# Performance work log

Measured on AMD Instinct MI355X. Metric: run time of the kernel, lower is better.

The kernel has to match this reference:

```python
"""One inference step of a hybrid diffusion / flow-matching backbone (DEPTH = 2 layers).

Trunk (shared by both request groups, same parameter arrays):
  layer 0 (even): adaLN-modulated RMSNorm -> ONE combined input projection feeding two parallel
                  head groups: [A] grouped-query attention (8 q heads / 2 kv heads, hd 128, per-head
                  RMS-normalised q/k, 2-D axial rotary on latent tokens, 128-query blocks) and
                  [B] bidirectional HGRN2 (8 heads, state 128x128, lower-bounded forget gates, chunkwise)
                  -> concat -> ONE output projection -> gated residal add;
                  adaLN-modulated RMSNorm -> squared-ReLU MLP (4*D) -> gated residual add
  layer 1 (odd):  adaLN-modulated RMSNorm -> [C] multi-scale centred pooling mixer (windows 2/4/8/16 on
                  four channel groups, minus identity, per-group linear, per-channel scale) -> gated
                  residual; then the squared-ReLU MLP sub-layer
  final RMSNorm.
Context tokens are modulated by c_ctx and read only context tokens; latent tokens are modulated by c
and read latent + cached context (attention: one softmax over latent keys + context keys; HGRN2:
each direction's latent scan starts from that direction's final context state; pooling: latent only).

Inputs:
  x_prompt        (BATCH, SEQ, D_MODEL)             context tokens of new requests (group i)
  x_sample        (DEC_BATCH, DEC_SEQ, D_MODEL)     noisy latent grid tokens (group ii), GRID_W = 64
  cache_k         (DEC_BATCH, N_AB, PAST_LEN, N_KV_HEADS, HEAD_DIM)  cached context keys (q/k-normed, no rotary)
  cache_v         (DEC_BATCH, N_AB, PAST_LEN, N_KV_HEADS, HEAD_DIM)  cached context values
  state_hgrn_fwd  (DEC_BATCH, N_AB, HG_HEADS, HG_DK, HG_DV)   final forward context scan state
  state_hgrn_bwd  (DEC_BATCH, N_AB, HG_HEADS, HG_DK, HG_DV)   final backward context scan state
  c               (DEC_BATCH, D_MODEL)  conditioning vectors;  c_ctx (D_MODEL,) learned context modulation
  (N_AB = (DEPTH+1)//2 = number of even layers) followed by the weights.
Output tuple:
  (y_prompt (BATCH, SEQ, D_MODEL), y_sample (DEC_BATCH, DEC_SEQ, D_MODEL),
   new_k (BATCH, N_AB, SEQ, N_KV_HEADS, HEAD_DIM), new_v (same),
   new_s_fwd (BATCH, N_AB, HG_HEADS, HG_DK, HG_DV), new_s_bwd (same))
"""
import jax, jax.numpy as jnp
from jax import lax

D_MODEL = 2048
BATCH = 16
SEQ = 256
DEPTH = 2
DEC_BATCH = 2
DEC_SEQ = 1024
PAST_LEN = 256

GRID_W = 64
HEAD_DIM = 128
N_Q_HEADS = 8
N_KV_HEADS = 2
Q_PER_KV = N_Q_HEADS // N_KV_HEADS
ATT_WIDTH = N_Q_HEADS * HEAD_DIM
KV_WIDTH = N_KV_HEADS * HEAD_DIM
HG_HEADS = 8
HG_DK = 128
HG_DV = 128
HG_KW = HG_HEADS * HG_DK
HG_VW = HG_HEADS * HG_DV
IN_AB = ATT_WIDTH + 2 * KV_WIDTH + 3 * HG_KW + 2 * HG_VW
MIX_WIDTH = ATT_WIDTH + HG_VW
N_AB_LAYERS = (DEPTH + 1) // 2
N_C_LAYERS = DEPTH // 2
POOL_WINDOWS = (2, 4, 8, 16)
POOL_GROUP = D_MODEL // len(POOL_WINDOWS)
D_FF = 4 * D_MODEL
Q_BLOCK = 128
HG_CHUNK = 16
ROPE_THETA = 10000.0
ROPE_HALF = HEAD_DIM // 2
EPS = 1e-6
N_MOD = 6


def rmsnorm(x, gain):
    xf = x.astype(jnp.float32)
    y = xf * lax.rsqrt(jnp.mean(xf * xf, axis=-1, keepdims=True) + EPS)
    return (y * gain.astype(jnp.float32)).astype(x.dtype)


def adaln_params(cvec, w_ada_l, b_ada_l):
    m = jax.nn.silu(cvec) @ w_ada_l + b_ada_l
    return jnp.split(m[:, None, :], N_MOD, axis=-1)


def modulate(x, gain, shift, scale):
    return rmsnorm(x, gain) * (1 + scale) + shift


def axial_rope(x):
    T = x.shape[1]
    rows = T // GRID_W
    row = jnp.repeat(jnp.arange(rows), GRID_W).astype(jnp.float32)
    col = jnp.tile(jnp.arange(GRID_W), rows).astype(jnp.float32)
    inv = ROPE_THETA ** (-jnp.arange(0, ROPE_HALF, 2, dtype=jnp.float32) / ROPE_HALF)
    ar = row[:, None] * inv
    ac = col[:, None] * inv
    ang = jnp.concatenate([ar, ar, ac, ac], axis=-1)
    bshape = (1, T) + (1,) * (x.ndim - 3) + (HEAD_DIM,)
    cos = jnp.cos(ang).reshape(bshape)
    sin = jnp.sin(ang).reshape(bshape)
    xf = x.astype(jnp.float32)
    a, b, c, d = jnp.split(xf, 4, axis=-1)
    rot = jnp.concatenate([-b, a, -d, c], axis=-1)
    return (xf * cos + rot * sin).astype(x.dtype)


def attend(q, k, v):
    B, Tq = q.shape[0], q.shape[1]
    nb = Tq // Q_BLOCK
    qb = jnp.moveaxis(q.reshape(B, nb, Q_BLOCK, N_KV_HEADS, Q_PER_KV, HEAD_DIM), 1, 0)
    scale = HEAD_DIM ** -0.5

    def one_block(qblk):
        s = jnp.einsum('bqhgd,bkhd->bhgqk', qblk, k).astype(jnp.float32) * scale
        p = jax.nn.softmax(s, axis=-1)
        return jnp.einsum('bhgqk,bkhd->bqhgd', p.astype(v.dtype), v)

    out = lax.map(one_block, qb)
    return jnp.moveaxis(out, 0, 1).reshape(B, Tq, ATT_WIDTH)


def hgrn_scan(q, logf, k, i, s0):
    B, T, H, _ = q.shape
    N = T // HG_CHUNK
    r = lambda a: a.reshape(B, N, HG_CHUNK, H, a.shape[-1])
    q, logf, k, i = r(q), r(logf), r(k), r(i)
    b = jnp.cumsum(logf, axis=2)
    mask = jnp.tril(jnp.ones((HG_CHUNK, HG_CHUNK), dtype=bool))
    diff = b[:, :, :, None] - b[:, :, None]
    decay = jnp.exp(jnp.where(mask[None, None, :, :, None, None], diff, -jnp.inf))
    att = jnp.einsum('bnthd,bnshd,bntshd->bnhts', q, k, decay)
    o = jnp.einsum('bnhts,bnshe->bnthe', att, i)
    b_last = b[:, :, -1]
    dS = jnp.einsum('bnshd,bnshe->bnhde', k * jnp.exp(b_last[:, :, None] - b), i)
    a = jnp.exp(b_last)

    def step(S, xs):
        a_n, dS_n = xs
        return a_n[..., None] * S + dS_n, S

    s_fin, s_starts = lax.scan(step, s0, (jnp.swapaxes(a, 0, 1), jnp.swapaxes(dS, 0, 1)))
    s_starts = jnp.swapaxes(s_starts, 0, 1)
    o = o + jnp.einsum('bnthd,bnhde->bnthe', q * jnp.exp(b), s_starts)
    return o.reshape(B, T, H, i.shape[-1]), s_fin


def mixer_ab(h, w_in, w_out, q_gain, k_gain, o_gain, lb, ctx_k=None, ctx_v=None, s0_f=None, s0_b=None):
    B, T, _ = h.shape
    latent = ctx_k is not None
    sizes = [ATT_WIDTH, KV_WIDTH, KV_WIDTH, HG_KW, HG_KW, HG_KW, HG_VW, HG_VW]
    pts, acc = [], 0
    for s in sizes[:-1]:
        acc += s
        pts.append(acc)
    q, k, v, hq, zf, zb, hi, hg = jnp.split(h @ w_in, pts, axis=-1)
    q = rmsnorm(q.reshape(B, T, N_KV_HEADS, Q_PER_KV, HEAD_DIM), q_gain)
    k = rmsnorm(k.reshape(B, T, N_KV_HEADS, HEAD_DIM), k_gain)
    v = v.reshape(B, T, N_KV_HEADS, HEAD_DIM)
    new_k, new_v = k, v
    if latent:
        q = axial_rope(q)
        k = jnp.concatenate([axial_rope(k), ctx_k.astype(k.dtype)], axis=1)
        v = jnp.concatenate([v, ctx_v.astype(v.dtype)], axis=1)
    att = attend(q, k, v)
    kshape = (B, T, HG_HEADS, HG_DK)
    hq = jax.nn.silu(hq.astype(jnp.float32)).reshape(kshape)
    f_f = lb[0] + (1 - lb[0]) * jax.nn.sigmoid(zf.astype(jnp.float32).reshape(kshape))
    f_b = lb[1] + (1 - lb[1]) * jax.nn.sigmoid(zb.astype(jnp.float32).reshape(kshape))
    iv = hi.astype(jnp.float32).reshape(B, T, HG_HEADS, HG_DV)
    if s0_f is None:
        s0_f = jnp.zeros((B, HG_HEADS, HG_DK, HG_DV), jnp.float32)
        s0_b = jnp.zeros((B, HG_HEADS, HG_DK, HG_DV), jnp.float32)
    o_f, s_f = hgrn_scan(hq, jnp.log(f_f), 1 - f_f, iv, s0_f.astype(jnp.float32))
    fl = lambda a: a[:, ::-1]
    o_b, s_b = hgrn_scan(fl(hq), fl(jnp.log(f_b)), fl(1 - f_b), fl(iv), s0_b.astype(jnp.float32))
    o = o_f + fl(o_b)
    o = rmsnorm(o, o_gain).reshape(B, T, HG_VW) * jax.nn.silu(hg.astype(jnp.float32))
    out = jnp.concatenate([att, o.astype(att.dtype)], axis=-1) @ w_out
    return out, (new_k, new_v, s_f.astype(h.dtype), s_b.astype(h.dtype))


def pool_mixer(h, w_pool_l, scale_l):
    B, T, _ = h.shape
    hf = h.astype(jnp.float32)
    cs = jnp.concatenate([jnp.zeros((B, 1, D_MODEL), jnp.float32), jnp.cumsum(hf, axis=1)], axis=1)
    t = jnp.arange(T)
    outs = []
    for g, w in enumerate(POOL_WINDOWS):
        lo_c, hi_c = g * POOL_GROUP, (g + 1) * POOL_GROUP
        lo = jnp.clip(t - w // 2, 0, T)
        hi = jnp.clip(t + w - w // 2, 0, T)
        csg = cs[:, :, lo_c:hi_c]
        mean = (csg[:, hi] - csg[:, lo]) / (hi - lo).astype(jnp.float32)[None, :, None]
        pooled = (mean - hf[:, :, lo_c:hi_c]).astype(h.dtype)
        outs.append(pooled @ w_pool_l[g])
    return jnp.concatenate(outs, axis=-1) * scale_l


def mlp(h, w1, w2):
    return jnp.square(jax.nn.relu(h @ w1)) @ w2


def setup_inputs(seed: int = 0) -> dict:
    key = jax.random.key(seed)
    ks = jax.random.split(key, 24)
    f32 = jnp.float32
    nrm = lambda k, shape, s=1.0: jax.random.normal(k, shape, f32) * s
    return {
        "x_prompt": nrm(ks[0], (BATCH, SEQ, D_MODEL)),
        "x_sample": nrm(ks[1], (DEC_BATCH, DEC_SEQ, D_MODEL)),
        "cache_k": nrm(ks[2], (DEC_BATCH, N_AB_LAYERS, PAST_LEN, N_KV_HEADS, HEAD_DIM)),
        "cache_v": nrm(ks[3], (DEC_BATCH, N_AB_LAYERS, PAST_LEN, N_KV_HEADS, HEAD_DIM)),
        "state_hgrn_fwd": nrm(ks[4], (DEC_BATCH, N_AB_LAYERS, HG_HEADS, HG_DK, HG_DV), 0.5),
        "state_hgrn_bwd": nrm(ks[5], (DEC_BATCH, N_AB_LAYERS, HG_HEADS, HG_DK, HG_DV), 0.5),
        "c": nrm(ks[6], (DEC_BATCH, D_MODEL)),
        "c_ctx": nrm(ks[7], (D_MODEL,)),
        "w_ada": nrm(ks[8], (DEPTH, D_MODEL, N_MOD * D_MODEL), 0.5 * D_MODEL ** -0.5),
        "b_ada": nrm(ks[9], (DEPTH, N_MOD * D_MODEL), 0.01),
        "norm_mix": 1.0 + nrm(ks[10], (DEPTH, D_MODEL), 0.02),
        "norm_mlp": 1.0 + nrm(ks[11], (DEPTH, D_MODEL), 0.02),
        "w_in_ab": nrm(ks[12], (N_AB_LAYERS, D_MODEL, IN_AB), D_MODEL ** -0.5),
        "w_out_ab": nrm(ks[13], (N_AB_LAYERS, MIX_WIDTH, D_MODEL), MIX_WIDTH ** -0.5),
        "q_norm": 1.0 + nrm(ks[14], (N_AB_LAYERS, HEAD_DIM), 0.02),
        "k_norm": 1.0 + nrm(ks[15], (N_AB_LAYERS, HEAD_DIM), 0.02),
        "hg_norm": 1.0 + nrm(ks[16], (N_AB_LAYERS, HG_DV), 0.02),
        "lb_raw": nrm(ks[17], (2, DEPTH + 1, HG_KW), 0.5),
        "w_pool": nrm(ks[18], (N_C_LAYERS, len(POOL_WINDOWS), POOL_GROUP, POOL_GROUP), POOL_GROUP ** -0.5),
        "pool_scale": 1.0 + nrm(ks[19], (N_C_LAYERS, D_MODEL), 0.1),
        "w_mlp_in": nrm(ks[20], (DEPTH, D_MODEL, D_FF), D_MODEL ** -0.5),
        "w_mlp_out": nrm(ks[21], (DEPTH, D_FF, D_MODEL), D_FF ** -0.5),
        "final_norm": 1.0 + nrm(ks[22], (D_MODEL,), 0.02),
    }


def reference(x_prompt, x_sample, cache_k, cache_v, state_hgrn_fwd, state_hgrn_bwd, c, c_ctx,
              w_ada, b_ada, norm_mix, norm_mlp, w_in_ab, w_out_ab, q_norm, k_norm, hg_norm, lb_raw,
              w_pool, pool_scale, w_mlp_in, w_mlp_out, final_norm):
    lb_all = jnp.cumsum(jax.nn.softmax(lb_raw.astype(jnp.float32), axis=1), axis=1)

    def run_stream(x, cvec, ctx):
        states = []
        for l in range(DEPTH):
            sh1, sc1, g1, sh2, sc2, g2 = adaln_params(cvec, w_ada[l], b_ada[l])
            h = modulate(x, norm_mix[l], sh1, sc1)
            j = l // 2
            if l % 2 == 0:
                lb_l = lb_all[:, l].reshape(2, HG_HEADS, HG_DK)
                if ctx is None:
                    mix, st = mixer_ab(h, w_in_ab[j], w_out_ab[j], q_norm[j], k_norm[j], hg_norm[j], lb_l)
                else:
                    mix, st = mixer_ab(h, w_in_ab[j], w_out_ab[j], q_norm[j], k_norm[j], hg_norm[j], lb_l,
                                       ctx_k=ctx[0][:, j], ctx_v=ctx[1][:, j],
                                       s0_f=ctx[2][:, j], s0_b=ctx[3][:, j])
                states.append(st)
            else:
                mix = pool_mixer(h, w_pool[j], pool_scale[j])
            x = x + g1 * mix
            h = modulate(x, norm_mlp[l], sh2, sc2)
            x = x + g2 * mlp(h, w_mlp_in[l], w_mlp_out[l])
        return rmsnorm(x, final_norm), states

    y_prompt, st_p = run_stream(x_prompt, c_ctx[None, :], None)
    y_sample, _ = run_stream(x_sample, c, (cache_k, cache_v, state_hgrn_fwd, state_hgrn_bwd))

    new_k = jnp.stack([s[0] for s in st_p], axis=1)
    new_v = jnp.stack([s[1] for s in st_p], axis=1)
    new_s_fwd = jnp.stack([s[2] for s in st_p], axis=1)
    new_s_bwd = jnp.stack([s[3] for s in st_p], axis=1)
    return (y_prompt, y_sample, new_k, new_v, new_s_fwd, new_s_bwd)
```

## Files before the change

### kernel.hip

```cpp
#include <hip/hip_runtime.h>
#include <hip/hip_bf16.h>
#include <cstdio>
#include <cstdint>

#ifndef MK_PER_PHASE
#define MK_PER_PHASE 0
#endif

#ifndef REP_PHASE
#define REP_PHASE -1
#endif
constexpr int DM = 2048, NTOK_P = 4096, NTOK_S = 2048, NTOK = 6144, SEQ_P = 256, SEQ_S = 1024, NB_P = 16, NB_S = 2, PAST = 256;
constexpr int IN_AB = 6656, DFF = 8192, NMODC = 12288;
constexpr int C_Q = 0, C_K = 1024, C_V = 1280, C_HQ = 1536, C_ZF = 2560, C_ZB = 3584, C_HI = 4608, C_HG = 5632;
constexpr float EPS = 1e-6f;

#define GAS __attribute__((address_space(1)))
#define LAS __attribute__((address_space(3)))
typedef unsigned short bf16_t;
typedef short bf16x8 __attribute__((ext_vector_type(8)));
typedef short s16x4 __attribute__((ext_vector_type(4)));
typedef float f32x4 __attribute__((ext_vector_type(4)));
typedef float f32x2 __attribute__((ext_vector_type(2)));
typedef float f32x16 __attribute__((ext_vector_type(16)));
typedef unsigned u32x4 __attribute__((ext_vector_type(4)));
typedef unsigned u32x2 __attribute__((ext_vector_type(2)));
typedef __bf16 bf16x2_t __attribute__((ext_vector_type(2)));
typedef GAS unsigned gu32;

__device__ __forceinline__ unsigned cvtpk(float lo, float hi) { f32x2 v = {lo, hi}; bf16x2_t b = __builtin_convertvector(v, bf16x2_t); return __builtin_bit_cast(unsigned, b); }
__device__ __forceinline__ float bf2f(unsigned short u) { return __uint_as_float(((unsigned)u) << 16); }
__device__ __forceinline__ float bflo(unsigned u) { return __uint_as_float(u << 16); }
__device__ __forceinline__ float bfhi(unsigned u) { return __uint_as_float(u & 0xffff0000u); }
__device__ __forceinline__ float siluf(float x) { return x / (1.f + __expf(-x)); }
__device__ __forceinline__ float wave_sum(float v) {
#pragma unroll
    for (int o = 1; o < 64; o <<= 1) v += __shfl_xor(v, o);
    return v;
}
__device__ __forceinline__ float half_sum(float v) {
#pragma unroll
    for (int o = 1; o < 32; o <<= 1) v += __shfl_xor(v, o);
    return v;
}

namespace pg8 {
#define PG8_LAS __attribute__((address_space(3)))
constexpr int BM = 256, BK = 64, HALF = 128, HTB = HALF * BK * 2, STAGE_BYTES = 8 * HTB, NXCD = 8, WGM = 8;
__host__ __device__ __forceinline__ int lds_byte(int r, int c) { const int st = (r >> 4) * 2 + (c >> 5), rr = r & 15, cc = c & 31, ob = rr * 64 + cc * 2; return st * 1024 + (ob ^ (((ob >> 9) & 1) << 5)); }
__host__ __device__ __forceinline__ void stage_rc(int b, int& R, int& C) { const int st = b / 1024, sb = b % 1024, swz = sb ^ (((sb >> 9) & 1) << 5); R = (st >> 1) * 16 + swz / 64; C = (st & 1) * 32 + (swz % 64) / 2; }
__host__ __device__ __forceinline__ int perm32(int rho) { const int n = rho >> 4, i = rho & 15; return 8 * (i >> 2) + 4 * n + (i & 3); }

struct Unit { int pm, pn; };
struct Gemm { const bf16_t* A; const bf16_t* Bt; int M, N, K, lda, ldb, apn_shift, apn_mul; };

struct StaticOrder {
    int nM, nN, nwg, G, c;
    __host__ __device__ void init(int M, int N, int G_, int c_) { nM = M / BM; nN = N / BM; nwg = nM * nN; G = G_; c = c_; }
    __host__ __device__ bool next(int i, Unit& u) const {
        const long L = (long)i * G + c; if (L >= nwg) return false;
        int wgid = (int)L; { const int q = nwg / NXCD, r = nwg % NXCD, xcd = wgid % NXCD, off = wgid / NXCD; wgid = (xcd < r ? xcd * (q + 1) : r * (q + 1) + (xcd - r) * q) + off; }
        const int nig = WGM * nN, gid = wgid / nig, fm = gid * WGM, gsz = (nM - fm) < WGM ? (nM - fm) : WGM;
        u.pm = fm + ((wgid % nig) % gsz); u.pn = (wgid % nig) / gsz; return true;
    }
};

template <class Epi, bool ALIGN_EPI = true>
__device__ __forceinline__ void gemm_phase(PG8_LAS unsigned char* lds, const Gemm g, const StaticOrder& S, const Epi& E) {
    const int tid = threadIdx.x, wid = __builtin_amdgcn_readfirstlane(tid >> 6), lane = tid & 63, wr = wid >> 2, wc = wid & 3, fr = lane & 15, fq = lane >> 4;
    const int K = g.K, nt = K / BK;
    unsigned voffA[2], voffB[2];
#pragma unroll
    for (int i = 0; i < 2; ++i) { int R, C; stage_rc(tid * 16 + i * 8192, R, C); const int Rb = Epi::PERM ? ((R & ~31) + perm32(R & 31)) : R;
        voffA[i] = (unsigned)(R * g.lda + C) * 2u; voffB[i] = (unsigned)(Rb * g.ldb + C) * 2u; }
    const size_t kstep = (size_t)(BK * 2);
    const size_t hstepA = (size_t)HALF * g.lda * 2, hstepB = (size_t)HALF * g.ldb * 2;
    const size_t tstepA = 2 * hstepA, tstepB = 2 * hstepB;
    const unsigned ldsw = (unsigned)wid * 1024u;
    const int aoff = lds_byte(wr * 64 + fr, fq * 8), boff = lds_byte(wc * 32 + fr, fq * 8);
#define PG8_SA(b, h) (((b) * 2 + (h)) * HTB)
#define PG8_SB(b, h) ((4 + (b) * 2 + (h)) * HTB)
#define PG8_STAGE(bufoff, gbase, voff) do { _Pragma("unroll") for (int _i = 0; _i < 2; ++_i) \
        __builtin_amdgcn_global_load_lds((const unsigned*)((const char*)(gbase) + (voff)[_i]), (PG8_LAS unsigned*)(lds + (bufoff) + ldsw + _i * 8192), 16, 0, 0); } while (0)
#define PG8_LDA(dst, b, h) do { _Pragma("unroll") for (int m = 0; m < 4; ++m) _Pragma("unroll") for (int k = 0; k < 2; ++k) dst[m][k] = *(const PG8_LAS bf16x8*)(lds + PG8_SA(b, h) + aoff + m * 2048 + k * 1024); } while (0)
#define PG8_LDB(dst, b, h) do { _Pragma("unroll") for (int n = 0; n < 2; ++n) _Pragma("unroll") for (int k = 0; k < 2; ++k) dst[n][k] = *(const PG8_LAS bf16x8*)(lds + PG8_SB(b, h) + boff + n * 2048 + k * 1024); } while (0)
#define PG8_MMA(ai, bj, At, Bt) do { __builtin_amdgcn_s_setprio(1); _Pragma("unroll") for (int m = 0; m < 4; ++m) _Pragma("unroll") for (int n = 0; n < 2; ++n) _Pragma("unroll") for (int k = 0; k < 2; ++k) \
        acc[ai][bj][m][n] = __builtin_amdgcn_mfma_f32_16x16x32_bf16(Bt[n][k], At[m][k], acc[ai][bj][m][n], 0, 0, 0); __builtin_amdgcn_s_setprio(0); } while (0)
#define PG8_WAIT_V(n) asm volatile("s_waitcnt vmcnt(" #n ")" ::: "memory")
#define PG8_WAIT_L(n) asm volatile("s_waitcnt lgkmcnt(" #n ")" ::: "memory")
#define PG8_BAR __builtin_amdgcn_s_barrier()
#define PG8_SCHED __builtin_amdgcn_sched_barrier(0)
#define PG8_AOFF(u) ((size_t)(((u).pn >> g.apn_shift) * g.apn_mul) * 2)
    Unit cur, nxt; int ui = 0;
    if (!S.next(0, cur)) return;
    f32x4 acc[2][2][4][2];
#pragma unroll
    for (int a = 0; a < 2; ++a)
#pragma unroll
        for (int b = 0; b < 2; ++b)
#pragma unroll
            for (int m = 0; m < 4; ++m)
#pragma unroll
                for (int n = 0; n < 2; ++n) acc[a][b][m][n] = (f32x4){0.f, 0.f, 0.f, 0.f};
    bf16x8 At[4][2], B0[2][2], B1[2][2];
    const char* cA = (const char*)g.A + (size_t)cur.pm * tstepA + PG8_AOFF(cur); const char* cB = (const char*)g.Bt + (size_t)cur.pn * tstepB;
    {
        PG8_STAGE(PG8_SB(0, 0), cB, voffB); PG8_STAGE(PG8_SB(0, 1), cB + hstepB, voffB); PG8_STAGE(PG8_SA(0, 0), cA, voffA); PG8_STAGE(PG8_SA(0, 1), cA + hstepA, voffA);
        if (wr == 1) PG8_BAR;
        PG8_WAIT_V(2); PG8_BAR;
        PG8_STAGE(PG8_SB(1, 0), cB + kstep, voffB); PG8_STAGE(PG8_SA(1, 0), cA + kstep, voffA); PG8_STAGE(PG8_SB(1, 1), cB + hstepB + kstep, voffB);
        PG8_WAIT_V(6); PG8_BAR;
    }
    for (;;) {
        const bool has_next = S.next(ui + 1, nxt);
        const char* nA = has_next ? (const char*)g.A + (size_t)nxt.pm * tstepA + PG8_AOFF(nxt) : cA; const char* nB = has_next ? (const char*)g.Bt + (size_t)nxt.pn * tstepB : cB;
        for (int t = 0; t < nt; t += 2) {
            const bool last = (t == nt - 2);
            const char* a1 = cA + (size_t)(t + 1) * kstep;
            const char* a2 = last ? nA : cA + (size_t)(t + 2) * kstep; const char* b2 = last ? nB : cB + (size_t)(t + 2) * kstep;
            const char* a3 = a2 + kstep; const char* b3 = b2 + kstep;
            PG8_LDB(B0, 0, 0); PG8_LDB(B1, 0, 1); PG8_SCHED; PG8_LDA(At, 0, 0); PG8_STAGE(PG8_SA(1, 1), a1 + hstepA, voffA);
            PG8_WAIT_V(8); PG8_WAIT_L(0); PG8_BAR; PG8_MMA(0, 0, At, B0); PG8_MMA(0, 1, At, B1); PG8_BAR; PG8_SCHED;
            PG8_LDA(At, 0, 1); PG8_STAGE(PG8_SB(0, 0), b2, voffB); PG8_STAGE(PG8_SB(0, 1), b2 + hstepB, voffB); PG8_STAGE(PG8_SA(0, 0), a2, voffA);
            PG8_WAIT_V(8); PG8_WAIT_L(0); PG8_BAR; PG8_MMA(1, 0, At, B0); PG8_MMA(1, 1, At, B1); PG8_BAR; PG8_SCHED;
            PG8_LDB(B0, 1, 0); PG8_LDB(B1, 1, 1); PG8_SCHED; PG8_LDA(At, 1, 0); PG8_STAGE(PG8_SA(0, 1), a2 + hstepA, voffA);
            PG8_WAIT_V(8); PG8_WAIT_L(0); PG8_BAR; PG8_MMA(0, 0, At, B0); PG8_MMA(0, 1, At, B1); PG8_BAR; PG8_SCHED;
            PG8_LDA(At, 1, 1); PG8_STAGE(PG8_SB(1, 0), b3, voffB); PG8_STAGE(PG8_SB(1, 1), b3 + hstepB, voffB); PG8_STAGE(PG8_SA(1, 0), a3, voffA);
            PG8_WAIT_V(8); PG8_WAIT_L(0); PG8_BAR; PG8_MMA(1, 0, At, B0); PG8_MMA(1, 1, At, B1); PG8_BAR; PG8_SCHED;
        }
        if constexpr (ALIGN_EPI) { if (wr == 0) PG8_BAR; }
        E(acc, cur, wr, wc, fr, fq);
        if (!has_next) break;
#pragma unroll
        for (int a = 0; a < 2; ++a)
#pragma unroll
            for (int b = 0; b < 2; ++b)
#pragma unroll
                for (int m = 0; m < 4; ++m)
#pragma unroll
                    for (int n = 0; n < 2; ++n) acc[a][b][m][n] = (f32x4){0.f, 0.f, 0.f, 0.f};
        cur = nxt; cA = nA; cB = nB; ++ui;
        if constexpr (ALIGN_EPI) { if (wr == 1) PG8_BAR; }
    }
    PG8_WAIT_V(0);
    if constexpr (!ALIGN_EPI) { if (wr == 0) PG8_BAR; }
    PG8_BAR;
#undef PG8_SA
#undef PG8_SB
#undef PG8_STAGE
#undef PG8_LDA
#undef PG8_LDB
#undef PG8_MMA
#undef PG8_WAIT_V
#undef PG8_WAIT_L
#undef PG8_BAR
#undef PG8_SCHED
#undef PG8_AOFF
}
}

constexpr size_t MiB = 1u << 20;
constexpr size_t WS_CTL = 0, CTL_ZERO_BYTES = 384 * 1024;
constexpr size_t WS_ROWSS = 64 * 1024;
constexpr size_t WS_SW = 160 * 1024;
constexpr size_t WS_MOD = 1 * MiB;
constexpr size_t WS_WIN = 2 * MiB;
constexpr size_t WS_WOUT = 28 * MiB;
constexpr size_t WS_WPOOL = 36 * MiB;
constexpr size_t WS_WM1 = 38 * MiB;
constexpr size_t WS_WM2 = 102 * MiB;
constexpr size_t WS_H = 166 * MiB;
constexpr size_t WS_ZB = 190 * MiB;
constexpr size_t WS_LF = 268 * MiB;
constexpr size_t WS_QN = 316 * MiB;
constexpr size_t WS_KP = 328 * MiB;
constexpr size_t WS_VP = 330 * MiB;
constexpr size_t WS_KS = 332 * MiB;
constexpr size_t WS_VS = 334 * MiB;
constexpr size_t WS_OF = 336 * MiB;
constexpr size_t WS_OB = 360 * MiB;
constexpr size_t WS_A2 = 384 * MiB;
constexpr size_t WS_XA = 408 * MiB;
constexpr size_t WS_U = 456 * MiB;
constexpr size_t WS_END = 552 * MiB;
constexpr int CW_BAR = 1024;

constexpr int RING_BYTES = 131072, LDSCTL_OFF = RING_BYTES, MISC_OFF = LDSCTL_OFF + 320, LDS_BYTES = 147456;
constexpr int NWAVES = 8;

#define RLX_AGENT __ATOMIC_RELAXED, __HIP_MEMORY_SCOPE_AGENT
#define LDS_WAIT() asm volatile("s_waitcnt lgkmcnt(0)" ::: "memory")
#define VM_WAIT() asm volatile("s_waitcnt vmcnt(0)" ::: "memory")

#define XB_TMO      128
#define XB_XCNT(j)  (256  + 64 * (j))
#define XB_XSUB(j)  (1280 + 64 * (j))
#define XB_XGEN(j)  (2304 + 64 * (j))
#define XB_TOP      3328
#define XB_TOPGEN   3392
#define XCD_BAR_WORDS 3456
#define XB_SPIN_CAP (1u << 18)
__device__ __forceinline__ unsigned xb_ld(unsigned* p)              { return __hip_atomic_load(p, __ATOMIC_RELAXED, __HIP_MEMORY_SCOPE_AGENT); }
__device__ __forceinline__ unsigned xb_add(unsigned* p, unsigned v) { return __hip_atomic_fetch_add(p, v, __ATOMIC_RELAXED, __HIP_MEMORY_SCOPE_AGENT); }
__device__ __forceinline__ unsigned xb_xcc_id() { return (unsigned)__builtin_amdgcn_s_getreg((3 << 11) | 20) & 0xFu; }
#define XB_SPIN(cond, bar) do { unsigned _sp = 0; while (cond) { __builtin_amdgcn_s_sleep(1); \
    if ((++_sp & 255u) == 0u) { if (xb_ld(&(bar)[XB_TMO])) break; if (_sp > XB_SPIN_CAP) { atomicAdd(&(bar)[XB_TMO], 1u); break; } } } } while (0)
struct XcdBarrier { unsigned* bar; unsigned x; volatile LAS unsigned* st; };
__device__ __forceinline__ XcdBarrier xcd_barrier_post(unsigned* bar, volatile LAS unsigned* st) {
    XcdBarrier b; b.bar = bar; b.x = xb_xcc_id(); b.st = st;
    if (threadIdx.x == 0) (void)xb_add(&bar[XB_XCNT(b.x)], 1u);
    return b;
}
__device__ __forceinline__ void xcd_barrier_complete(unsigned* bar, unsigned x, unsigned& nloc, unsigned& nx) {
    const unsigned G = gridDim.x * gridDim.y * gridDim.z;
    unsigned sum, cnt, mine, sp = 0u;
    for (;;) {
        sum = 0u; cnt = 0u; mine = 0u;
#pragma unroll
        for (unsigned j = 0; j < 16; ++j) { const unsigned c = xb_ld(&bar[XB_XCNT(j)]); sum += c; cnt += (c > 0u) ? 1u : 0u; mine = (j == x) ? c : mine; }
        if (sum == G) break;
        __builtin_amdgcn_s_sleep(1);
        if ((++sp & 255u) == 0u) { if (xb_ld(&bar[XB_TMO])) break; if (sp > XB_SPIN_CAP) { atomicAdd(&bar[XB_TMO], 1u); break; } }
    }
    nloc = mine > 0u ? mine : 1u; nx = cnt > 0u ? cnt : 1u;
}
__device__ __forceinline__ void xcd_barrier(const XcdBarrier& b) {
    asm volatile("s_waitcnt vmcnt(0)" ::: "memory");
    __syncthreads();
    if (threadIdx.x == 0) {
        unsigned* bar = b.bar;
        __builtin_amdgcn_s_waitcnt(0);
        unsigned nloc = b.st[0], nx = b.st[1];
        if (nloc == 0u) { xcd_barrier_complete(bar, b.x, nloc, nx); b.st[0] = nloc; b.st[1] = nx; }
        const unsigned old = xb_add(&bar[XB_XSUB(b.x)], 1u);
        const unsigned gen = old / nloc;
        if (old + 1u == (gen + 1u) * nloc) {
            __builtin_amdgcn_fence(__ATOMIC_RELEASE, "agent");
            asm volatile("s_waitcnt vmcnt(0)" ::: "memory");
            const unsigned og = xb_add(&bar[XB_TOP], 1u);
            const unsigned tg = og / nx;
            if (og + 1u == (tg + 1u) * nx) xb_add(&bar[XB_TOPGEN], 1u);
            else XB_SPIN(xb_ld(&bar[XB_TOPGEN]) == tg, bar);
            __builtin_amdgcn_fence(__ATOMIC_ACQUIRE, "agent");
            xb_add(&bar[XB_XGEN(b.x)], 1u);
            asm volatile("s_waitcnt vmcnt(0)" ::: "memory");
        } else {
            XB_SPIN(xb_ld(&bar[XB_XGEN(b.x)]) == gen, bar);
            __builtin_amdgcn_fence(__ATOMIC_ACQUIRE, "agent");
            asm volatile("s_waitcnt vmcnt(0)" ::: "memory");
        }
    }
    __syncthreads();
}

struct Args { const float* in[23]; float* out; unsigned char* ws; int ph_lo, ph_hi; };

__device__ __forceinline__ int cvec_of_row(int row) { return row < NTOK_P ? 0 : 1 + ((row - NTOK_P) >> 10); }
__device__ __forceinline__ const float* xin_row(const Args& a, int row) { return row < NTOK_P ? a.in[0] + (size_t)row * DM : a.in[1] + (size_t)(row - NTOK_P) * DM; }

struct EpiIn {
    static constexpr bool PERM = true;
    bf16_t* ZB; float* LF; const float* lb_raw;
    __device__ __forceinline__ void operator()(const f32x4 (&acc)[2][2][4][2], const pg8::Unit& u, int wr, int wc, int fr, int fq) const {
        const int row0 = u.pm * 256 + wr * 64 + fr, colt = u.pn * 256, cl = wc * 32 + 8 * fq;
        if (colt >= C_ZF && colt < C_HI) {
#pragma unroll
            for (int bj = 0; bj < 2; ++bj) {
                const int c2 = colt + bj * 128 + cl - C_ZF, dir = c2 >> 10, ch = c2 & 1023;
                float lb[8];
#pragma unroll
                for (int e = 0; e < 8; ++e) { const float x0 = lb_raw[dir * 3072 + ch + e], x1 = lb_raw[dir * 3072 + 1024 + ch + e], x2 = lb_raw[dir * 3072 + 2048 + ch + e];
                    lb[e] = 1.f / (1.f + __expf(x1 - x0) + __expf(x2 - x0)); }
#pragma unroll
                for (int ai = 0; ai < 2; ++ai)
#pragma unroll
                    for (int m = 0; m < 4; ++m) {
                        float* dst = LF + (size_t)(row0 + ai * 128 + m * 16) * 2048 + c2;
                        f32x4 o[2];
#pragma unroll
                        for (int n = 0; n < 2; ++n)
#pragma unroll
                            for (int e = 0; e < 4; ++e) { const float z = acc[ai][bj][m][n][e], sg = 1.f / (1.f + __expf(-z)), l = lb[n * 4 + e]; o[n][e] = __logf(l + (1.f - l) * sg); }
                        *(f32x4*)dst = o[0]; *(f32x4*)(dst + 4) = o[1];
                    }
            }
        } else {
            const bool act = (colt >= C_HQ && colt < C_ZF) || colt >= C_HG;
#pragma unroll
            for (int ai = 0; ai < 2; ++ai)
#pragma unroll
                for (int m = 0; m < 4; ++m) {
                    bf16_t* rowp = ZB + (size_t)(row0 + ai * 128 + m * 16) * IN_AB + colt + cl;
#pragma unroll
                    for (int bj = 0; bj < 2; ++bj) { f32x4 v0 = acc[ai][bj][m][0], v1 = acc[ai][bj][m][1];
                        if (act) {
#pragma unroll
                            for (int e = 0; e < 4; ++e) { v0[e] = siluf(v0[e]); v1[e] = siluf(v1[e]); } }
                        u32x4 w; w.x = cvtpk(v0[0], v0[1]); w.y = cvtpk(v0[2], v0[3]); w.z = cvtpk(v1[0], v1[1]); w.w = cvtpk(v1[2], v1[3]);
                        *(u32x4*)(rowp + bj * 128) = w; }
                }
        }
    }
};
struct EpiRes {
    static constexpr bool PERM = false;
    const float* baseP; const float* baseS; float* out; const float* gate; const float* pscale;
    bf16_t* XG; const float* ngain; const float* nsc;
    float* rowss;
    __device__ __forceinline__ void operator()(const f32x4 (&acc)[2][2][4][2], const pg8::Unit& u, int wr, int wc, int fr, int fq) const {
        const int col0 = u.pn * 256 + wc * 32 + 4 * fq;
        const int cv = u.pm < 16 ? 0 : 1 + ((u.pm - 16) >> 2);
        const float* gp = gate + (size_t)cv * 2 * NMODC;
        const float* bp = u.pm < 16 ? baseP + (size_t)u.pm * 256 * DM : baseS + (size_t)(u.pm - 16) * 256 * DM;
        float* op = out + (size_t)u.pm * 256 * DM;
        float ss[2][4];
#pragma unroll
        for (int ai = 0; ai < 2; ++ai)
#pragma unroll
            for (int m = 0; m < 4; ++m) ss[ai][m] = 0.f;
#pragma unroll
        for (int bj = 0; bj < 2; ++bj)
#pragma unroll
            for (int n = 0; n < 2; ++n) {
                const int col = col0 + bj * 128 + n * 16;
                f32x4 g4 = *(const f32x4*)(gp + col);
                if (pscale) g4 = g4 * *(const f32x4*)(pscale + col);
                f32x4 gm = {0.f, 0.f, 0.f, 0.f};
                if (XG) gm = *(const f32x4*)(ngain + col) * (*(const f32x4*)(nsc + (size_t)cv * 2 * NMODC + col) + 1.f);
#pragma unroll
                for (int ai = 0; ai < 2; ++ai)
#pragma unroll
                    for (int m = 0; m < 4; ++m) { const size_t off = (size_t)(ai * 128 + wr * 64 + m * 16 + fr) * DM + col;
                        const f32x4 b = *(const f32x4*)(bp + off); const f32x4 x = b + g4 * acc[ai][bj][m][n]; *(f32x4*)(op + off) = x;
                        ss[ai][m] += (x.x * x.x + x.y * x.y) + (x.z * x.z + x.w * x.w);
                        if (XG) { const f32x4 y = x * gm; u32x2 w; w.x = cvtpk(y.x, y.y); w.y = cvtpk(y.z, y.w); *(u32x2*)(XG + (size_t)u.pm * 256 * DM + off) = w; } }
            }
#pragma unroll
        for (int ai = 0; ai < 2; ++ai)
#pragma unroll
            for (int m = 0; m < 4; ++m) { float s = ss[ai][m]; s += __shfl_xor(s, 16); s += __shfl_xor(s, 32);
                if (fq == 0) atomicAdd(rowss + u.pm * 256 + ai * 128 + wr * 64 + m * 16 + fr, s); }
    }
};
struct EpiRelu2 {
    static constexpr bool PERM = true;
    bf16_t* U; const float* rowss; const float* sW;
    __device__ __forceinline__ void operator()(const f32x4 (&acc)[2][2][4][2], const pg8::Unit& u, int wr, int wc, int fr, int fq) const {
        const int row0 = u.pm * 256 + wr * 64 + fr, col0 = u.pn * 256 + wc * 32 + 8 * fq;
        const int cv = u.pm < 16 ? 0 : 1 + ((u.pm - 16) >> 2);
        f32x4 sw[2][2];
#pragma unroll
        for (int bj = 0; bj < 2; ++bj)
#pragma unroll
            for (int n = 0; n < 2; ++n) sw[bj][n] = *(const f32x4*)(sW + (size_t)cv * DFF + col0 + bj * 128 + 4 * n);
#pragma unroll
        for (int ai = 0; ai < 2; ++ai)
#pragma unroll
            for (int m = 0; m < 4; ++m) { const int row = row0 + ai * 128 + m * 16; bf16_t* rowp = U + (size_t)row * DFF + col0;
                const float rs = rsqrtf(rowss[row] * (1.f / DM) + EPS);
#pragma unroll
                for (int bj = 0; bj < 2; ++bj) { f32x4 v0 = acc[ai][bj][m][0] * rs + sw[bj][0], v1 = acc[ai][bj][m][1] * rs + sw[bj][1];
#pragma unroll
                    for (int e = 0; e < 4; ++e) { const float a = fmaxf(v0[e], 0.f), b = fmaxf(v1[e], 0.f); v0[e] = a * a; v1[e] = b * b; }
                    u32x4 w; w.x = cvtpk(v0[0], v0[1]); w.y = cvtpk(v0[2], v0[3]); w.z = cvtpk(v1[0], v1[1]); w.w = cvtpk(v1[2], v1[3]);
                    *(u32x4*)(rowp + bj * 128) = w; } }
    }
};

__device__ __forceinline__ void p0_transpose_item(const float* W, int K, int N, bf16_t* WT, int row_off, LAS float* scr, int item, int lane, const float* shp = nullptr, float* sWp = nullptr) {
    const int nblk = N / 32, kb = item / nblk, nb = item % nblk, k0 = 64 * kb, n0 = 32 * nb;
#pragma unroll 8
    for (int i = 0; i < 32; ++i) { const int kk = 2 * i + (lane >> 5); scr[kk * 33 + (lane & 31)] = W[(size_t)(k0 + kk) * N + n0 + (lane & 31)]; }
    LDS_WAIT(); asm volatile("" ::: "memory");
    if (shp) {
        const float h0 = shp[k0 + lane], h1 = shp[2 * NMODC + k0 + lane], h2 = shp[4 * NMODC + k0 + lane];
        float s0 = 0.f, s1 = 0.f, s2 = 0.f; const int n = lane & 31;
#pragma unroll 4
        for (int k = 0; k < 64; ++k) { const float w = scr[k * 33 + n];
            s0 += w * __builtin_bit_cast(float, __builtin_amdgcn_readlane(__builtin_bit_cast(int, h0), k));
            s1 += w * __builtin_bit_cast(float, __builtin_amdgcn_readlane(__builtin_bit_cast(int, h1), k));
            s2 += w * __builtin_bit_cast(float, __builtin_amdgcn_readlane(__builtin_bit_cast(int, h2), k)); }
        if (lane < 32) { atomicAdd(sWp + n0 + n, s0); atomicAdd(sWp + DFF + n0 + n, s1); atomicAdd(sWp + 2 * DFF + n0 + n, s2); }
    }
    const int c = lane & 7;
#pragma unroll
    for (int j = 0; j < 4; ++j) { const int n = (lane >> 3) + 8 * j; const LAS float* s = scr + (8 * c) * 33 + n;
        u32x4 o; o.x = cvtpk(s[0 * 33], s[1 * 33]); o.y = cvtpk(s[2 * 33], s[3 * 33]); o.z = cvtpk(s[4 * 33], s[5 * 33]); o.w = cvtpk(s[6 * 33], s[7 * 33]);
        *(u32x4*)(WT + (size_t)(row_off + n0 + n) * K + k0 + 8 * c) = o; }
    LDS_WAIT(); asm volatile("" ::: "memory");
}
__device__ __forceinline__ void p0_ada_item(const Args& a, LAS unsigned char* lds, int wi, int tid) {
    LAS float* sc = (LAS float*)lds;
    LAS float* red = (LAS float*)(lds + 24576);
    const int l = wi >> 7, col0 = 96 * (wi & 127);
    for (int i = tid; i < 3 * 2048; i += 512) { const int v = i >> 11, k = i & 2047; const float x = v == 0 ? a.in[7][k] : a.in[6][(v - 1) * 2048 + k]; sc[i] = siluf(x); }
    __syncthreads();
    const int c4 = tid % 24, r = tid / 24;
    if (r < 21) {
        f32x4 a0 = {0.f, 0.f, 0.f, 0.f}, a1 = a0, a2 = a0;
        const float* wp = a.in[8] + (size_t)l * 2048 * NMODC + col0 + 4 * c4;
#pragma unroll 4
        for (int k = r; k < 2048; k += 21) { const f32x4 w = *(const f32x4*)(wp + (size_t)k * NMODC); a0 += w * sc[k]; a1 += w * sc[2048 + k]; a2 += w * sc[4096 + k]; }
        LAS float* rp = red + (r * 24 + c4) * 12;
        *(LAS f32x4*)rp = a0; *(LAS f32x4*)(rp + 4) = a1; *(LAS f32x4*)(rp + 8) = a2;
    }
    __syncthreads();
    if (tid < 288) { const int v = tid / 96, c = tid % 96; float s = 0.f;
        for (int rr = 0; rr < 21; ++rr) s += red[(rr * 24 + (c >> 2)) * 12 + v * 4 + (c & 3)];
        float* mod = (float*)(a.ws + WS_MOD);
        mod[(size_t)v * 2 * NMODC + l * NMODC + col0 + c] = s + a.in[9][l * NMODC + col0 + c]; }
    __syncthreads();
}

constexpr int I_IN = 32 * 208, I_OUT = 32 * 64, I_POOL = 8 * 16, I_M1 = 32 * 256, I_M2 = 128 * 64;
constexpr int R_IN = 0, R_OUT = R_IN + I_IN, R_M1_0 = R_OUT + I_OUT, R_M2_0 = R_M1_0 + I_M1, R_POOL = R_M2_0 + I_M2, R_M1_1 = R_POOL + 4 * I_POOL, R_M2_1 = R_M1_1 + I_M1, R_END = R_M2_1 + I_M2;
__device__ __forceinline__ void transpose_dispatch(const Args& a, int it, LAS float* scr, int lane) {
    unsigned char* ws = a.ws;
    const float* MOD = (const float*)(ws + WS_MOD); float* SW = (float*)(ws + WS_SW);
    if (it < R_OUT) { p0_transpose_item(a.in[12], 2048, IN_AB, (bf16_t*)(ws + WS_WIN), 0, scr, it - R_IN, lane); return; }
    if (it < R_M1_0) { p0_transpose_item(a.in[13], 2048, 2048, (bf16_t*)(ws + WS_WOUT), 0, scr, it - R_OUT, lane); return; }
    if (it < R_M2_0) { p0_transpose_item(a.in[20], 2048, DFF, (bf16_t*)(ws + WS_WM1), 0, scr, it - R_M1_0, lane, MOD + 3 * 2048, SW); return; }
    if (it < R_POOL) { p0_transpose_item(a.in[21], DFF, 2048, (bf16_t*)(ws + WS_WM2), 0, scr, it - R_M2_0, lane); return; }
    if (it < R_M1_1) { const int r = it - R_POOL, g = r / I_POOL; p0_transpose_item(a.in[18] + (size_t)g * 512 * 512, 512, 512, (bf16_t*)(ws + WS_WPOOL), g * 512, scr, r % I_POOL, lane); return; }
    if (it < R_M2_1) { p0_transpose_item(a.in[20] + (size_t)2048 * DFF, 2048, DFF, (bf16_t*)(ws + WS_WM1) + (size_t)DFF * 2048, 0, scr, it - R_M1_1, lane, MOD + NMODC + 3 * 2048, SW + 3 * DFF); return; }
    p0_transpose_item(a.in[21] + (size_t)DFF * 2048, DFF, 2048, (bf16_t*)(ws + WS_WM2) + (size_t)2048 * DFF, 0, scr, it - R_M2_1, lane);
}
__device__ __forceinline__ void bg_transposes(const Args& a, LAS unsigned char* lds, int lo, int hi, int w, int nw, int wave, int lane) {
    LAS float* scr = (LAS float*)(lds + wave * 16384);
    for (int it = lo + w; it < hi; it += nw) transpose_dispatch(a, it, scr, lane);
}

__device__ __forceinline__ void norm_rows_bf16(const Args& a, const float* xa  , const float* gain, int layer, int soff, bf16_t* H, int gw, int ngw, int lane) {
    const float* mod = (const float*)(a.ws + WS_MOD);
    for (int row = gw; row < NTOK; row += ngw) {
        const float* xr = xa ? xa + (size_t)row * DM : xin_row(a, row);
        const float* mp = mod + (size_t)cvec_of_row(row) * 2 * NMODC + layer * NMODC + soff;
        f32x4 v[8]; float ss = 0.f;
#pragma unroll
        for (int j = 0; j < 8; ++j) { v[j] = *(const f32x4*)(xr + 4 * (lane + 64 * j)); ss += v[j].x * v[j].x + v[j].y * v[j].y + v[j].z * v[j].z + v[j].w * v[j].w; }
        const float rstd = rsqrtf(wave_sum(ss) * (1.f / DM) + EPS);
#pragma unroll
        for (int j = 0; j < 8; ++j) { const int c = 4 * (lane + 64 * j);
            const f32x4 g = *(const f32x4*)(gain + c), sh = *(const f32x4*)(mp + c), sc = *(const f32x4*)(mp + 2048 + c);
            const f32x4 y = v[j] * rstd * g * (sc + 1.f) + sh;
            u32x2 w; w.x = cvtpk(y.x, y.y); w.y = cvtpk(y.z, y.w);
            *(u32x2*)(H + (size_t)row * DM + c) = w; }
    }
}
__device__ __forceinline__ void norm_rows_f32(const Args& a, const float* xa, const float* gain, int layer, int soff  , float* O, int gw, int ngw, int lane) {
    const float* mod = (const float*)(a.ws + WS_MOD);
    for (int row = gw; row < NTOK; row += ngw) {
        const float* xr = xa + (size_t)row * DM;
        const float* mp = mod + (size_t)cvec_of_row(row) * 2 * NMODC + layer * NMODC + (soff < 0 ? 0 : soff);
        f32x4 v[8]; float ss = 0.f;
#pragma unroll
        for (int j = 0; j < 8; ++j) { v[j] = *(const f32x4*)(xr + 4 * (lane + 64 * j)); ss += v[j].x * v[j].x + v[j].y * v[j].y + v[j].z * v[j].z + v[j].w * v[j].w; }
        const float rstd = rsqrtf(wave_sum(ss) * (1.f / DM) + EPS);
#pragma unroll
        for (int j = 0; j < 8; ++j) { const int c = 4 * (lane + 64 * j);
            const f32x4 g = *(const f32x4*)(gain + c);
            f32x4 y = v[j] * rstd * g;
            if (soff >= 0) { const f32x4 sh = *(const f32x4*)(mp + c), sc = *(const f32x4*)(mp + 2048 + c); y = y * (sc + 1.f) + sh; }
            *(f32x4*)(O + (size_t)row * DM + c) = y; }
    }
}
template <int HW> __device__ __forceinline__ void pool_out(const LAS float* T, bf16_t* P, int row0, int t0, int Tseq, int cb, int tid) {
    const int cq = tid & 63, tgp = tid >> 6;
#pragma unroll
    for (int j = 0; j < 8; ++j) { const int tl = tgp * 8 + j, t = t0 + tl;
        f32x4 s = {0.f, 0.f, 0.f, 0.f};
#pragma unroll
        for (int d = -HW; d < HW; ++d) { const int u = t + d; const f32x4 v = *(const LAS f32x4*)(T + (tl + 8 + d) * 256 + cq * 4); if (u >= 0 && u < Tseq) s += v; }
        const int lo = max(t - HW, 0), hi = min(t + HW, Tseq);
        const f32x4 x = *(const LAS f32x4*)(T + (tl + 8) * 256 + cq * 4);
        const f32x4 y = s * (1.f / (float)(hi - lo)) - x;
        u32x2 w; w.x = cvtpk(y.x, y.y); w.y = cvtpk(y.z, y.w);
        *(u32x2*)(P + (size_t)(row0 + tl) * DM + cb * 256 + cq * 4) = w; }
}
__device__ __forceinline__ void pool_phase(const Args& a, LAS unsigned char* lds, const float* XA, const float* rowss, bf16_t* P, int bx, int G, int tid) {
    LAS float* T = (LAS float*)lds;
    const float* MOD = (const float*)(a.ws + WS_MOD);
    const int lane = tid & 63, wave = tid >> 6;
    for (int item = bx; item < 768; item += G) {
        const int tt = item >> 3, cb = item & 7, g = cb >> 1, row0 = tt * 64;
        int s0, Tseq;
        if (row0 < NTOK_P) { s0 = row0 & ~255; Tseq = SEQ_P; } else { s0 = NTOK_P + ((row0 - NTOK_P) & ~1023); Tseq = SEQ_S; }
        const int t0 = row0 - s0, c = cb * 256 + lane * 4;
        const float* mp = MOD + (size_t)cvec_of_row(row0) * 2 * NMODC + NMODC;
        const f32x4 gmul = *(const f32x4*)(a.in[10] + 2048 + c) * (*(const f32x4*)(mp + 2048 + c) + 1.f), sh = *(const f32x4*)(mp + c);
        for (int rr = wave; rr < 80; rr += 8) { const int t = t0 - 8 + rr;
            if (t >= 0 && t < Tseq) { const int row = s0 + t; const float rstd = rsqrtf(rowss[row] * (1.f / DM) + EPS);
                const f32x4 x = *(const f32x4*)(XA + (size_t)row * DM + c);
                *(LAS f32x4*)(T + rr * 256 + lane * 4) = x * rstd * gmul + sh; } }
        __syncthreads();
        switch (g) { case 0: pool_out<1>(T, P, row0, t0, Tseq, cb, tid); break; case 1: pool_out<2>(T, P, row0, t0, Tseq, cb, tid); break;
                     case 2: pool_out<4>(T, P, row0, t0, Tseq, cb, tid); break; default: pool_out<8>(T, P, row0, t0, Tseq, cb, tid); break; }
        __syncthreads();
    }
}
__device__ __forceinline__ void final_rows(const float* XA, const float* rowss, const float* gain, float* O, int gw, int ngw, int lane) {
    for (int row = gw; row < NTOK; row += ngw) { const float rstd = rsqrtf(rowss[row] * (1.f / DM) + EPS);
#pragma unroll
        for (int j = 0; j < 8; ++j) { const int c = 4 * (lane + 64 * j);
            *(f32x4*)(O + (size_t)row * DM + c) = *(const f32x4*)(XA + (size_t)row * DM + c) * rstd * *(const f32x4*)(gain + c); } }
}

__device__ __forceinline__ void post_token(const Args& a, int row, int lane) {
    const bf16_t* ZB = (const bf16_t*)(a.ws + WS_ZB);
    bf16_t* QN = (bf16_t*)(a.ws + WS_QN);
    const bool samp = row >= NTOK_P;
    const int bb = samp ? (row - NTOK_P) >> 10 : row >> 8, t = samp ? (row - NTOK_P) & 1023 : row & 255;
    const int e0 = (lane & 31) * 4, hsel = lane >> 5;
    const int sect = e0 >> 5;
    float cs[4], sn[4];
    if (samp) {
        const float pos = (float)((sect < 2) ? (t >> 6) : (t & 63));
#pragma unroll
        for (int i = 0; i < 4; ++i) { const int j = (e0 + i) & 31; const float inv = exp2f(-(float)j * 0.41524101186092033f); const float ang = pos * inv; cs[i] = __cosf(ang); sn[i] = __sinf(ang); }
    }
#pragma unroll
    for (int p = 0; p < 6; ++p) {
        const int col = p * 256 + lane * 4;
        const u32x2 raw = *(const u32x2*)(ZB + (size_t)row * IN_AB + col);
        float y[4] = {bflo(raw.x), bfhi(raw.x), bflo(raw.y), bfhi(raw.y)};
        if (p < 5) {
            const float ss = half_sum(y[0] * y[0] + y[1] * y[1] + y[2] * y[2] + y[3] * y[3]);
            const float rstd = rsqrtf(ss * (1.f / 128.f) + EPS);
            const f32x4 g = *(const f32x4*)((p < 4 ? a.in[14] : a.in[15]) + e0);
            y[0] *= rstd * g.x; y[1] *= rstd * g.y; y[2] *= rstd * g.z; y[3] *= rstd * g.w;
        }
        if (!samp && p >= 4) {
            float* o = a.out + (p == 4 ? 12582912 : 13631488) + (size_t)row * 256 + lane * 4;
            *(f32x4*)o = (f32x4){y[0], y[1], y[2], y[3]};
        }
        if (samp && p < 5) {
#pragma unroll
            for (int i = 0; i < 4; ++i) { const float py = __shfl_xor(y[i], 8); const float rot = (sect & 1) ? py : -py; y[i] = y[i] * cs[i] + rot * sn[i]; }
        }
        u32x2 w; w.x = cvtpk(y[0], y[1]); w.y = cvtpk(y[2], y[3]);
        if (p < 4) *(u32x2*)(QN + (size_t)row * 1024 + col) = w;
        else {
            bf16_t* dst;
            if (samp) dst = (bf16_t*)(a.ws + (p == 4 ? WS_KS : WS_VS)) + ((size_t)(bb * 2 + hsel) * 1280 + t) * 128 + e0;
            else      dst = (bf16_t*)(a.ws + (p == 4 ? WS_KP : WS_VP)) + ((size_t)(bb * 2 + hsel) * 256 + t) * 128 + e0;
            *(u32x2*)dst = w;
        }
    }
}
__device__ __forceinline__ void cache_item(const Args& a, int item, int lane) {
    const int which = item >> 9, b = (item >> 8) & 1, t = item & 255, hsel = lane >> 5, e0 = (lane & 31) * 4;
    const f32x4 v = *(const f32x4*)(a.in[2 + which] + ((size_t)(b * 256 + t) * 2 + hsel) * 128 + e0);
    bf16_t* dst = (bf16_t*)(a.ws + (which == 0 ? WS_KS : WS_VS)) + ((size_t)(b * 2 + hsel) * 1280 + 1024 + t) * 128 + e0;
    u32x2 w; w.x = cvtpk(v.x, v.y); w.y = cvtpk(v.z, v.w);
    *(u32x2*)dst = w;
}
__device__ __forceinline__ void combine_token(const Args& a, int row, int lane) {
    const float* OF = (const float*)(a.ws + WS_OF); const float* OB = (const float*)(a.ws + WS_OB);
    const bf16_t* ZB = (const bf16_t*)(a.ws + WS_ZB); bf16_t* A2 = (bf16_t*)(a.ws + WS_A2);
    const int e0 = (lane & 31) * 4;
    const f32x4 g = *(const f32x4*)(a.in[16] + e0);
#pragma unroll
    for (int p = 0; p < 4; ++p) {
        const int col = p * 256 + lane * 4;
        const f32x4 o = *(const f32x4*)(OF + (size_t)row * 1024 + col) + *(const f32x4*)(OB + (size_t)row * 1024 + col);
        const float ss = half_sum(o.x * o.x + o.y * o.y + o.z * o.z + o.w * o.w);
        const float rstd = rsqrtf(ss * (1.f / 128.f) + EPS);
        const u32x2 raw = *(const u32x2*)(ZB + (size_t)row * IN_AB + C_HG + col);
        const f32x4 y = o * rstd * g * (f32x4){bflo(raw.x), bfhi(raw.x), bflo(raw.y), bfhi(raw.y)};
        u32x2 w; w.x = cvtpk(y.x, y.y); w.y = cvtpk(y.z, y.w);
        *(u32x2*)(A2 + (size_t)row * DM + 1024 + col) = w;
    }
}

constexpr int HG_ROW = 136, HG_TROW = 40;
constexpr int HG_QI = 0, HG_KI = 32 * HG_ROW * 2, HG_QS = 2 * 32 * HG_ROW * 2, HG_KST = 3 * 32 * HG_ROW * 2, HG_IT = HG_KST + 128 * HG_TROW * 2, HG_A = HG_IT + 128 * HG_TROW * 2, HG_GT = HG_A + 512, HG_SEQ_BYTES = HG_GT + 4096;
static_assert(HG_SEQ_BYTES % 16 == 0 && 2 * HG_SEQ_BYTES <= RING_BYTES, "hgrn lds");
__device__ __forceinline__ int crow(int r, int hi) { return (r & 3) + 8 * (r >> 2) + 4 * hi; }
__device__ __forceinline__ int kpos(int k) { const int kp = k & 15; return (k & 16) + (((kp >> 2) & 1) << 3) + ((kp >> 3) << 2) + (kp & 3); }
#define MFMA32(a, b, c) __builtin_amdgcn_mfma_f32_32x32x16_bf16((a), (b), (c), 0, 0, 0)
__device__ __forceinline__ bf16x8 pack8(const f32x16& x, int s) {
    u32x4 p; p.x = cvtpk(x[8 * s], x[8 * s + 1]); p.y = cvtpk(x[8 * s + 2], x[8 * s + 3]); p.z = cvtpk(x[8 * s + 4], x[8 * s + 5]); p.w = cvtpk(x[8 * s + 6], x[8 * s + 7]);
    return __builtin_bit_cast(bf16x8, p);
}
__device__ __forceinline__ void hgrn_task(const Args& a, LAS unsigned char* lds0, int task, int tid) {
    const bool samp = task < 16;
    const int bb = samp ? task >> 3 : (task - 16) >> 3, hh = task & 7;
    const int rowbase = samp ? NTOK_P + bb * SEQ_S : bb * SEQ_P, NCH = samp ? SEQ_S / 32 : SEQ_P / 32;
    const int dir = tid >> 8, tl = tid & 255, lane = tid & 63, wq = (tid >> 6) & 3, r32 = lane & 31, hi = lane >> 5;
    LAS unsigned char* L = lds0 + dir * HG_SEQ_BYTES;
    const bf16_t* ZB = (const bf16_t*)(a.ws + WS_ZB); const float* LF = (const float*)(a.ws + WS_LF);
    float* OUT = (float*)(a.ws + (dir == 0 ? WS_OF : WS_OB));
    const int cg = tl & 31, tg = tl >> 5, e0 = 32 * wq;
    f32x16 S[4];
    if (samp) { const float* s0 = a.in[4 + dir] + (size_t)(bb * 8 + hh) * 16384;
#pragma unroll
        for (int db = 0; db < 4; ++db)
#pragma unroll
            for (int i = 0; i < 16; ++i) S[db][i] = s0[(size_t)(32 * db + crow(i, hi)) * 128 + e0 + r32];
    } else {
#pragma unroll
        for (int db = 0; db < 4; ++db)
#pragma unroll
            for (int i = 0; i < 16; ++i) S[db][i] = 0.f;
    }
    f32x4 lf[4]; u32x2 qv[4], iv[4];
#define HG_LOAD(ch) do { _Pragma("unroll") for (int jj = 0; jj < 4; ++jj) { const int j = 4 * tg + jj; \
        const int row = rowbase + (dir == 0 ? 32 * (ch) + j : 32 * (NCH - 1 - (ch)) + 31 - j); \
        lf[jj] = *(const f32x4*)(LF + (size_t)row * 2048 + dir * 1024 + hh * 128 + 4 * cg); \
        qv[jj] = *(const u32x2*)(ZB + (size_t)row * IN_AB + C_HQ + hh * 128 + 4 * cg); \
        iv[jj] = *(const u32x2*)(ZB + (size_t)row * IN_AB + C_HI + hh * 128 + 4 * cg); } } while (0)
    HG_LOAD(0);
    for (int ch = 0; ch < NCH; ++ch) {
        f32x4 cb[4]; cb[0] = lf[0]; cb[1] = cb[0] + lf[1]; cb[2] = cb[1] + lf[2]; cb[3] = cb[2] + lf[3];
        *(LAS f32x4*)(L + HG_GT + (tg * 128 + 4 * cg) * 4) = cb[3];
        __syncthreads();
        f32x4 off = {0.f, 0.f, 0.f, 0.f}, bm = off, bl = off;
#pragma unroll
        for (int g = 0; g < 8; ++g) { const f32x4 t4 = *(const LAS f32x4*)(L + HG_GT + (g * 128 + 4 * cg) * 4); if (g < tg) off += t4; if (g < 4) bm += t4; bl += t4; }
        f32x4 em, elm;
#pragma unroll
        for (int c = 0; c < 4; ++c) { em[c] = __expf(bm[c]); elm[c] = __expf(bl[c] - bm[c]); }
        if (tg == 0) { f32x4 av;
#pragma unroll
            for (int c = 0; c < 4; ++c) av[c] = __expf(bl[c]);
            *(LAS f32x4*)(L + HG_A + 16 * cg) = av; }
        float kI_[4][4], kS_[4][4], iv_[4][4];
#pragma unroll
        for (int jj = 0; jj < 4; ++jj) {
            const int j = 4 * tg + jj;
            const float q4[4] = {bflo(qv[jj].x), bfhi(qv[jj].x), bflo(qv[jj].y), bfhi(qv[jj].y)};
            iv_[jj][0] = bflo(iv[jj].x); iv_[jj][1] = bfhi(iv[jj].x); iv_[jj][2] = bflo(iv[jj].y); iv_[jj][3] = bfhi(iv[jj].y);
            float qI[4], qS[4];
#pragma unroll
            for (int c = 0; c < 4; ++c) {
                const float b = off[c] + cb[jj][c];
                const float E1 = __expf(fminf(fmaxf(b - bm[c], -80.f), 80.f)), R1 = 1.f / E1;
                const float kk = 1.f - __expf(lf[jj][c]);
                qI[c] = q4[c] * E1; qS[c] = qI[c] * em[c];
                kI_[jj][c] = kk * R1; kS_[jj][c] = kI_[jj][c] * elm[c];
            }
            u32x2 w; w.x = cvtpk(qI[0], qI[1]); w.y = cvtpk(qI[2], qI[3]);
            *(LAS u32x2*)(L + HG_QI + (j * HG_ROW + 4 * cg) * 2) = w;
            w.x = cvtpk(kI_[jj][0], kI_[jj][1]); w.y = cvtpk(kI_[jj][2], kI_[jj][3]);
            *(LAS u32x2*)(L + HG_KI + (j * HG_ROW + 4 * cg) * 2) = w;
            w.x = cvtpk(qS[0], qS[1]); w.y = cvtpk(qS[2], qS[3]);
            *(LAS u32x2*)(L + HG_QS + (j * HG_ROW + (4 * cg & ~31) + kpos(4 * cg & 31)) * 2) = w;
        }
        {
            const int p0 = kpos(4 * tg);
#pragma unroll
            for (int c = 0; c < 4; ++c) { u32x2 w; w.x = cvtpk(kS_[0][c], kS_[1][c]); w.y = cvtpk(kS_[2][c], kS_[3][c]);
                *(LAS u32x2*)(L + HG_KST + ((4 * cg + c) * HG_TROW + p0) * 2) = w;
                w.x = cvtpk(iv_[0][c], iv_[1][c]); w.y = cvtpk(iv_[2][c], iv_[3][c]);
                *(LAS u32x2*)(L + HG_IT + ((4 * cg + c) * HG_TROW + p0) * 2) = w; }
        }
        if (ch + 1 < NCH) HG_LOAD(ch + 1);
        __syncthreads();
        f32x16 x;
#pragma unroll
        for (int i = 0; i < 16; ++i) x[i] = 0.f;
#pragma unroll
        for (int ks = 0; ks < 8; ++ks) {
            const bf16x8 fa = *(const LAS bf16x8*)(L + HG_KI + (r32 * HG_ROW + 16 * ks + 8 * hi) * 2);
            const bf16x8 fb = *(const LAS bf16x8*)(L + HG_QI + (r32 * HG_ROW + 16 * ks + 8 * hi) * 2);
            x = MFMA32(fa, fb, x);
        }
#pragma unroll
        for (int i = 0; i < 16; ++i) x[i] = (crow(i, hi) <= r32) ? x[i] : 0.f;
        f32x16 y;
#pragma unroll
        for (int i = 0; i < 16; ++i) y[i] = 0.f;
        bf16x8 fi[2];
#pragma unroll
        for (int ks = 0; ks < 2; ++ks) {
            fi[ks] = *(const LAS bf16x8*)(L + HG_IT + ((e0 + r32) * HG_TROW + 16 * ks + 8 * hi) * 2);
            y = MFMA32(fi[ks], pack8(x, ks), y);
        }
#pragma unroll
        for (int db = 0; db < 4; ++db)
#pragma unroll
            for (int ks = 0; ks < 2; ++ks) {
                const bf16x8 fq_ = *(const LAS bf16x8*)(L + HG_QS + (r32 * HG_ROW + 32 * db + 16 * ks + 8 * hi) * 2);
                y = MFMA32(pack8(S[db], ks), fq_, y);
            }
        {
            const int row = rowbase + (dir == 0 ? 32 * ch + r32 : 32 * (NCH - 1 - ch) + 31 - r32);
            float* op = OUT + (size_t)row * 1024 + hh * 128 + e0 + 4 * hi;
#pragma unroll
            for (int g4 = 0; g4 < 4; ++g4) *(f32x4*)(op + 8 * g4) = (f32x4){y[4 * g4], y[4 * g4 + 1], y[4 * g4 + 2], y[4 * g4 + 3]};
        }
#pragma unroll
        for (int db = 0; db < 4; ++db) {
#pragma unroll
            for (int g4 = 0; g4 < 4; ++g4) { const f32x4 a4 = *(const LAS f32x4*)(L + HG_A + (32 * db + 8 * g4 + 4 * hi) * 4);
#pragma unroll
                for (int c = 0; c < 4; ++c) S[db][4 * g4 + c] *= a4[c]; }
#pragma unroll
            for (int ks = 0; ks < 2; ++ks) {
                const bf16x8 fk = *(const LAS bf16x8*)(L + HG_KST + ((32 * db + r32) * HG_TROW + 16 * ks + 8 * hi) * 2);
                S[db] = MFMA32(fk, fi[ks], S[db]);
            }
        }
    }
#undef HG_LOAD
    if (!samp) { float* so = a.out + (dir == 0 ? 14680064 : 16777216) + (size_t)(bb * 8 + hh) * 16384;
#pragma unroll
        for (int db = 0; db < 4; ++db)
#pragma unroll
            for (int i = 0; i < 16; ++i) so[(size_t)(32 * db + crow(i, hi)) * 128 + e0 + r32] = S[db][i];
    }
    __syncthreads();
}

namespace att {
constexpr int D = 128, NW = 8, QBLK = 32, KVBLK = 64;
constexpr float SCALE = 0.088388347648318440f;
constexpr float THR = 0.f;
constexpr int LDQ = 1024, LDK = 128, LDO = 2048;
constexpr int SHM_V = KVBLK * D * 2, SHM_K = KVBLK * D * 2, SHM_ATTN = 2 * SHM_V + 2 * SHM_K + NW * 64 * 4;
#define KSWZ(row, colB) ((row) * 256 + ((colB) ^ (((row) & 7) << 4)))
#define SBAR() __builtin_amdgcn_sched_barrier(0)
__device__ __forceinline__ unsigned cvtpk_a(float lo, float hi) { unsigned r; asm volatile("v_cvt_pk_bf16_f32 %0, %1, %2" : "=v"(r) : "v"(lo), "v"(hi)); return r; }
__device__ __forceinline__ void partialSM(f32x16& p0, f32x16& p1, float& m_reg, float& mn, float& alpha) {
  constexpr float C = SCALE * 1.4426950408889634f;
  float pmax = p0[0]; for (int r = 1; r < 16; ++r) pmax = fmaxf(pmax, p0[r]); for (int r = 0; r < 16; ++r) pmax = fmaxf(pmax, p1[r]);
  { auto rr = __builtin_amdgcn_permlane32_swap(__float_as_uint(pmax), __float_as_uint(pmax), false, false);
    pmax = fmaxf(__uint_as_float(rr[0]), __uint_as_float(rr[1])); }
  if (__builtin_expect(__all(pmax - m_reg <= THR / SCALE), 1)) { mn = m_reg; alpha = 1.f; }
  else { mn = fmaxf(m_reg, pmax); alpha = __builtin_amdgcn_exp2f((m_reg - mn) * C); m_reg = mn; }
  float mnC = -mn * C;
  for (int r = 0; r < 16; ++r) p0[r] = fmaf(p0[r], C, mnC); for (int r = 0; r < 16; ++r) p1[r] = fmaf(p1[r], C, mnC);
  for (int r = 0; r < 16; ++r) p0[r] = __builtin_amdgcn_exp2f(p0[r]);
}
__device__ __forceinline__ void finishSM(f32x16& p0, f32x16& p1, float alpha, float& l_reg, bf16x8& pa0, bf16x8& pa1, bf16x8& pa2, bf16x8& pa3) {
  for (int r = 0; r < 16; ++r) p1[r] = __builtin_amdgcn_exp2f(p1[r]);
  float ps = 0; for (int r = 0; r < 16; ++r) ps += p0[r]; for (int r = 0; r < 16; ++r) ps += p1[r];
  { auto rr = __builtin_amdgcn_permlane32_swap(__float_as_uint(ps), __float_as_uint(ps), false, false);
    ps = __uint_as_float(rr[0]) + __uint_as_float(rr[1]); }
  l_reg = l_reg * alpha + ps;
#define PK4(P, BASE, OUT) do { unsigned a0 = cvtpk_a(P[BASE + 0], P[BASE + 1]), a1 = cvtpk_a(P[BASE + 2], P[BASE + 3]);   \
    unsigned b0 = cvtpk_a(P[BASE + 4], P[BASE + 5]), b1 = cvtpk_a(P[BASE + 6], P[BASE + 7]);                              \
    auto r0 = __builtin_amdgcn_permlane32_swap(a0, b0, false, false); auto r1 = __builtin_amdgcn_permlane32_swap(a1, b1, false, false); \
    u32x4 w = {r0[0], r1[0], r0[1], r1[1]}; OUT = *reinterpret_cast<bf16x8*>(&w); } while (0)
  PK4(p0, 0, pa0); PK4(p0, 8, pa1); PK4(p1, 0, pa2); PK4(p1, 8, pa3);
#undef PK4
}
__device__ __forceinline__ void qkt(f32x16& p0, f32x16& p1, const bf16_t* Ks, const bf16x8* qr, int r32, int hi) {
  p0 = f32x16{}; p1 = f32x16{};
  for (int d0 = 0; d0 < 8; ++d0) { int cb = (d0 * 16 + hi * 8) * 2;
    bf16x8 b0 = *reinterpret_cast<const bf16x8*>((const char*)Ks + KSWZ(r32, cb));
    bf16x8 b1 = *reinterpret_cast<const bf16x8*>((const char*)Ks + KSWZ(32 + r32, cb));
    p0 = __builtin_amdgcn_mfma_f32_32x32x16_bf16(b0, qr[d0], p0, 0, 0, 0);
    p1 = __builtin_amdgcn_mfma_f32_32x32x16_bf16(b1, qr[d0], p1, 0, 0, 0); }
}
__device__ __forceinline__ int v_st(int k, int c) { const int kk = (k & ~0xC) | ((k & 4) << 1) | ((k & 8) >> 1); return ((kk >> 3) * 4 + (c >> 5)) * 512 + ((kk & 7) * 32 + (c & 31)) * 2; }
__device__ __forceinline__ int v_rd_base(int lane) { return ((lane & 3) << 3) | (((lane >> 2) & 3) << 6) | (((lane >> 4) & 1) << 5) | (((lane >> 5) & 1) << 8); }
constexpr int v_rd_off(int d0, int ks, int half) { return d0 * 512 + ks * 4096 + half * 2048; }
template <int OFF> __device__ __forceinline__ s16x4 tr_read(int vb) {
  s16x4 r; asm volatile("ds_read_b64_tr_b16 %0, %1 offset:%2" : "=&v"(r) : "v"(vb), "i"(OFF) : "memory"); return r;
}
template <int D0> __device__ __forceinline__ void pv_one(f32x16& od, int vb, bf16x8 pa0, bf16x8 pa1, bf16x8 pa2, bf16x8 pa3) {
  const s16x4 l0 = tr_read<v_rd_off(D0, 0, 0)>(vb), h0 = tr_read<v_rd_off(D0, 0, 1)>(vb), l1 = tr_read<v_rd_off(D0, 1, 0)>(vb), h1 = tr_read<v_rd_off(D0, 1, 1)>(vb);
  const s16x4 l2 = tr_read<v_rd_off(D0, 2, 0)>(vb), h2 = tr_read<v_rd_off(D0, 2, 1)>(vb), l3 = tr_read<v_rd_off(D0, 3, 0)>(vb), h3 = tr_read<v_rd_off(D0, 3, 1)>(vb);
  asm volatile("s_waitcnt lgkmcnt(0)" ::: "memory"); SBAR();
#define PK(L, H) (bf16x8){L[0], L[1], L[2], L[3], H[0], H[1], H[2], H[3]}
  od = __builtin_amdgcn_mfma_f32_32x32x16_bf16(pa0, PK(l0, h0), od, 0, 0, 0);
  od = __builtin_amdgcn_mfma_f32_32x32x16_bf16(pa1, PK(l1, h1), od, 0, 0, 0);
  od = __builtin_amdgcn_mfma_f32_32x32x16_bf16(pa2, PK(l2, h2), od, 0, 0, 0);
  od = __builtin_amdgcn_mfma_f32_32x32x16_bf16(pa3, PK(l3, h3), od, 0, 0, 0);
#undef PK
}
__device__ __forceinline__ void pv_d0(f32x16* o, int vb, bf16x8 pa0, bf16x8 pa1, bf16x8 pa2, bf16x8 pa3) {
  pv_one<0>(o[0], vb, pa0, pa1, pa2, pa3); pv_one<1>(o[1], vb, pa0, pa1, pa2, pa3); pv_one<2>(o[2], vb, pa0, pa1, pa2, pa3); pv_one<3>(o[3], vb, pa0, pa1, pa2, pa3);
}
__device__ __forceinline__ void attn_dense_body(const bf16_t* __restrict__ Qb, const bf16_t* __restrict__ Kh, const bf16_t* __restrict__ Vh,
                                                bf16_t* __restrict__ Ob, int seq, char* lds) {
  const int tid = threadIdx.x, wid = tid >> 6, lane = tid & 63, r32 = lane & 31, hi = lane >> 5;
  bf16_t* V_lds = (bf16_t*)lds; bf16_t* K_lds = (bf16_t*)(lds + 2 * SHM_V);
  float* ws = (float*)(lds + 2 * SHM_V + 2 * SHM_K) + wid * 64; float* li_l = ws; float* al_l = ws + 32;
  float m_reg = -1e30f, l_reg = 0; f32x16 o[4] = {}; bf16x8 qr[8];
  const bf16_t* Qw = Qb + (long)(wid * QBLK + r32) * LDQ + hi * 8;
#pragma unroll
  for (int d0 = 0; d0 < 8; ++d0) qr[d0] = *reinterpret_cast<const bf16x8*>(Qw + d0 * 16);
  const int sr = tid >> 4, sc = (tid & 15) * 8, vst0 = v_st(sr, sc), vst1 = v_st(32 + sr, sc);
  const int vb0 = (int)(uintptr_t)V_lds + v_rd_base(lane);
  struct { bf16x8 vs0, vs1, ks0, ks1; } sr_[2];
#define LD8(p) (*reinterpret_cast<const bf16x8*>(p))
#define SLOAD(i, k0) do { sr_[i].vs0 = LD8(&Vh[(long)((k0) + sr) * LDK + sc]); sr_[i].vs1 = LD8(&Vh[(long)((k0) + 32 + sr) * LDK + sc]); \
    sr_[i].ks0 = LD8(&Kh[(long)((k0) + sr) * LDK + sc]); sr_[i].ks1 = LD8(&Kh[(long)((k0) + 32 + sr) * LDK + sc]); } while (0)
#define SWRITE(b, i) do { *(bf16x8*)((char*)V_lds + (b) * SHM_V + vst0) = sr_[i].vs0;          \
    *(bf16x8*)((char*)V_lds + (b) * SHM_V + vst1) = sr_[i].vs1; int kc = sc * 2;               \
    *(bf16x8*)((char*)K_lds + (b) * SHM_K + KSWZ(sr, kc)) = sr_[i].ks0;                       \
    *(bf16x8*)((char*)K_lds + (b) * SHM_K + KSWZ(32 + sr, kc)) = sr_[i].ks1; } while (0)
#define SWAIT() asm volatile("s_waitcnt vmcnt(4)" ::: "memory")
#define RESC(a) do { if (__any((a) < 1.f)) { if (hi == 0) al_l[r32] = (a); asm volatile("s_waitcnt lgkmcnt(0)" ::: "memory"); \
    for (int d = 0; d < 4; ++d) for (int r = 0; r < 16; ++r) o[d][r] *= al_l[crow(r, hi)]; } } while (0)
  f32x16 pA0, pA1, pB0, pB1; float mnA, mnB, alA, alB; bf16x8 pa0, pa1, pa2, pa3; const int NT = seq / KVBLK;
  constexpr int SE = 0, SO = 1;
  SLOAD(SE, 0); asm volatile("s_waitcnt vmcnt(0)" ::: "memory"); SWRITE(0, SE); __syncthreads();
  qkt(pA0, pA1, K_lds, qr, r32, hi); partialSM(pA0, pA1, m_reg, mnA, alA);
  SLOAD(SO, KVBLK); if (2 < NT) SLOAD(SE, 2 * KVBLK);
  SWAIT(); SWRITE(1, SO); __syncthreads();
  for (int j = 1; j + 1 < NT; j += 2) {
    SBAR(); qkt(pB0, pB1, (bf16_t*)((char*)K_lds + SHM_K), qr, r32, hi);
    finishSM(pA0, pA1, alA, l_reg, pa0, pa1, pa2, pa3); SBAR();
    SLOAD(SO, (j + 2) * KVBLK); SBAR();
    pv_d0(o, vb0, pa0, pa1, pa2, pa3); partialSM(pB0, pB1, m_reg, mnB, alB);
    __syncthreads(); SWAIT(); SWRITE(0, SE);
    RESC(alB); __syncthreads();
    SBAR(); qkt(pA0, pA1, K_lds, qr, r32, hi);
    finishSM(pB0, pB1, alB, l_reg, pa0, pa1, pa2, pa3); SBAR();
    if (j + 3 < NT) SLOAD(SE, (j + 3) * KVBLK); SBAR();
    pv_d0(o, vb0 + (int)SHM_V, pa0, pa1, pa2, pa3); partialSM(pA0, pA1, m_reg, mnA, alA);
    __syncthreads(); SWAIT(); SWRITE(1, SO);
    RESC(alA); __syncthreads();
  }
  SBAR(); qkt(pB0, pB1, (bf16_t*)((char*)K_lds + SHM_K), qr, r32, hi);
  finishSM(pA0, pA1, alA, l_reg, pa0, pa1, pa2, pa3); SBAR();
  pv_d0(o, vb0, pa0, pa1, pa2, pa3); partialSM(pB0, pB1, m_reg, mnB, alB);
  __syncthreads(); RESC(alB);
  finishSM(pB0, pB1, alB, l_reg, pa0, pa1, pa2, pa3); SBAR();
  pv_d0(o, vb0 + (int)SHM_V, pa0, pa1, pa2, pa3);
  if (hi == 0) li_l[r32] = l_reg; asm volatile("s_waitcnt lgkmcnt(0)" ::: "memory");
  float rli[16];
#pragma unroll
  for (int r = 0; r < 16; ++r) rli[r] = __builtin_amdgcn_rcpf(li_l[crow(r, hi)]);
  bf16_t* Ow = Ob + (long)(wid * QBLK) * LDO;
#pragma unroll
  for (int r = 0; r < 16; ++r) { int orow = crow(r, hi);
    for (int d0 = 0; d0 < 4; ++d0) { const float v = o[d0][r] * rli[r]; Ow[(long)orow * LDO + d0 * 32 + r32] = (bf16_t)(cvtpk(v, v) & 0xffffu); } }
  __syncthreads();
#undef LD8
#undef SLOAD
#undef SWRITE
#undef SWAIT
#undef RESC
}
#undef SBAR
}

constexpr int N_PHASES = 13;
__global__ void __launch_bounds__(NWAVES * 64, 2) fwd_kernel(Args args) {
    extern __shared__ __attribute__((aligned(16))) unsigned char lds_raw[];
    LAS unsigned char* lds = (LAS unsigned char*)lds_raw;
    volatile LAS unsigned* MISC = (volatile LAS unsigned*)(lds + MISC_OFF);
    const int tid = threadIdx.x, lane = tid & 63, wave = __builtin_amdgcn_readfirstlane(tid >> 6);
    const int G = gridDim.x, bx = blockIdx.x;
    const int gw = bx * NWAVES + wave, NGW = G * NWAVES;
    gu32* ctl = (gu32*)(args.ws + WS_CTL);
    for (int u = tid; u < (LDS_BYTES - LDSCTL_OFF) / 4; u += NWAVES * 64) ((LAS unsigned*)(lds + LDSCTL_OFF))[u] = 0u;
    __syncthreads();
    XcdBarrier bar; bar.bar = (unsigned*)(ctl + CW_BAR); bar.x = 0; bar.st = nullptr;
    if (!MK_PER_PHASE) bar = xcd_barrier_post((unsigned*)(ctl + CW_BAR), MISC + 8);
    const int lo = args.ph_lo, hi = args.ph_hi;
#define IN(k) (lo <= (k) && (k) < hi)
#define SEAM(k) do { if (IN(k) && IN((k) + 1)) xcd_barrier(bar); } while (0)
#define W_IN ((bf16_t*)(args.ws + WS_WIN))
#define W_OUT ((bf16_t*)(args.ws + WS_WOUT))
#define W_POOL ((bf16_t*)(args.ws + WS_WPOOL))
#define W_M1 ((bf16_t*)(args.ws + WS_WM1))
#define W_M2 ((bf16_t*)(args.ws + WS_WM2))
#define Hb ((bf16_t*)(args.ws + WS_H))
#define ZB ((bf16_t*)(args.ws + WS_ZB))
#define LFb ((float*)(args.ws + WS_LF))
#define A2 ((bf16_t*)(args.ws + WS_A2))
#define XA ((float*)(args.ws + WS_XA))
#define Ub ((bf16_t*)(args.ws + WS_U))
#define MOD ((const float*)(args.ws + WS_MOD))
#define ROWSS ((float*)(args.ws + WS_ROWSS))
#define SW ((float*)(args.ws + WS_SW))
#define IDLE_FIRST(nwg) (((nwg) % G) ? ((nwg) % G) : 0)

    if (IN(0)) {
        const int hG = G / 2;
        if (bx < hG) { for (int wi = bx; wi < 128; wi += hG) p0_ada_item(args, lds, wi, tid); }
        else bg_transposes(args, lds, R_IN, R_OUT, (bx - hG) * NWAVES + wave, (G - hG) * NWAVES, wave, lane);
    }
    SEAM(0);
    if (IN(1)) norm_rows_bf16(args, nullptr, args.in[10], 0, 0, Hb, gw, NGW, lane);
    SEAM(1);
    if (IN(2)) { pg8::Gemm g{Hb, W_IN, NTOK, IN_AB, 2048, 2048, 2048, 0, 0}; pg8::StaticOrder S; S.init(NTOK, IN_AB, G, bx);
        EpiIn E{ZB, LFb, args.in[17]}; pg8::gemm_phase<EpiIn>(lds, g, S, E);
        const int f = IDLE_FIRST(624); if (bx >= f) bg_transposes(args, lds, R_OUT, R_M2_0, (bx - f) * NWAVES + wave, (G - f) * NWAVES, wave, lane); }
    SEAM(2);
    if (IN(3)) {
        for (int row = gw; row < NTOK; row += NGW) post_token(args, row, lane);
        for (int it = gw; it < 1024; it += NGW) cache_item(args, it, lane);
        __syncthreads();
        for (int task = bx; task < 144; task += G) hgrn_task(args, lds, task, tid);
        if (G > 144) { if (bx >= 144) bg_transposes(args, lds, R_M2_0, R_POOL, (bx - 144) * NWAVES + wave, (G - 144) * NWAVES, wave, lane); }
        else bg_transposes(args, lds, R_M2_0, R_POOL, gw, NGW, wave, lane);
    }
    SEAM(3);
    if (IN(4)) {
        for (int u = bx; u < 192; u += G) {
            const bf16_t *Q, *K, *V; bf16_t* O; int seq;
            if (u < 64) { const int b = u >> 5, h = (u >> 2) & 7, qb = u & 3; const size_t row0 = NTOK_P + b * SEQ_S + qb * 256;
                Q = (const bf16_t*)(args.ws + WS_QN) + row0 * 1024 + h * 128; O = A2 + row0 * DM + h * 128;
                K = (const bf16_t*)(args.ws + WS_KS) + (size_t)(b * 2 + (h >> 2)) * 1280 * 128; V = (const bf16_t*)(args.ws + WS_VS) + (size_t)(b * 2 + (h >> 2)) * 1280 * 128; seq = 1280; }
            else { const int v = u - 64, b = v >> 3, h = v & 7; const size_t row0 = b * 256;
                Q = (const bf16_t*)(args.ws + WS_QN) + row0 * 1024 + h * 128; O = A2 + row0 * DM + h * 128;
                K = (const bf16_t*)(args.ws + WS_KP) + (size_t)(b * 2 + (h >> 2)) * 256 * 128; V = (const bf16_t*)(args.ws + WS_VP) + (size_t)(b * 2 + (h >> 2)) * 256 * 128; seq = 256; }
            att::attn_dense_body(Q, K, V, O, seq, (char*)lds_raw);
        }
        {
            const int nfree = G > 192 ? G - 192 : G, fb = G > 192 ? bx - 192 : bx;
            if (fb >= 0) for (int row = fb * NWAVES + wave; row < NTOK; row += nfree * NWAVES) combine_token(args, row, lane);
        }
    }
    SEAM(4);
    if (IN(5)) { pg8::Gemm g{A2, W_OUT, NTOK, DM, 2048, 2048, 2048, 0, 0}; pg8::StaticOrder S; S.init(NTOK, DM, G, bx);
        EpiRes E{args.in[0], args.in[1], XA, MOD + 2 * 2048, nullptr, Hb, args.in[11], MOD + 4 * 2048, ROWSS}; pg8::gemm_phase<EpiRes>(lds, g, S, E);
        const int f = IDLE_FIRST(192); if (bx >= f) for (int wi = 128 + (bx - f); wi < 256; wi += G - f) p0_ada_item(args, lds, wi, tid); }
    SEAM(5);
    if (IN(6)) { pg8::Gemm g{Hb, W_M1, NTOK, DFF, 2048, 2048, 2048, 0, 0}; pg8::StaticOrder S; S.init(NTOK, DFF, G, bx);
        EpiRelu2 E{Ub, ROWSS, SW}; pg8::gemm_phase<EpiRelu2>(lds, g, S, E); }
    SEAM(6);
    if (IN(7)) { pg8::Gemm g{Ub, W_M2, NTOK, DM, DFF, DFF, DFF, 0, 0}; pg8::StaticOrder S; S.init(NTOK, DM, G, bx);
        EpiRes E{XA, XA + (size_t)NTOK_P * DM, XA, MOD + 5 * 2048, nullptr, nullptr, nullptr, nullptr, ROWSS + NTOK}; pg8::gemm_phase<EpiRes>(lds, g, S, E);
        const int f = IDLE_FIRST(192); if (bx >= f) bg_transposes(args, lds, R_POOL, R_END, (bx - f) * NWAVES + wave, (G - f) * NWAVES, wave, lane); }
    SEAM(7);
    if (IN(8)) pool_phase(args, lds, XA, ROWSS + NTOK, Hb, bx, G, tid);
    SEAM(8);
    if (IN(9)) { pg8::Gemm g{Hb, W_POOL, NTOK, DM, 512, 2048, 512, 1, 512}; pg8::StaticOrder S; S.init(NTOK, DM, G, bx);
        EpiRes E{XA, XA + (size_t)NTOK_P * DM, XA, MOD + NMODC + 2 * 2048, args.in[19], A2, args.in[11] + 2048, MOD + NMODC + 4 * 2048, ROWSS + 2 * NTOK}; pg8::gemm_phase<EpiRes>(lds, g, S, E); }
    SEAM(9);
    if (IN(10)) { pg8::Gemm g{A2, W_M1 + (size_t)DFF * 2048, NTOK, DFF, 2048, 2048, 2048, 0, 0}; pg8::StaticOrder S; S.init(NTOK, DFF, G, bx);
        EpiRelu2 E{Ub, ROWSS + 2 * NTOK, SW + 3 * DFF}; pg8::gemm_phase<EpiRelu2>(lds, g, S, E); }
    SEAM(10);
    if (IN(11)) { pg8::Gemm g{Ub, W_M2 + (size_t)2048 * DFF, NTOK, DM, DFF, DFF, DFF, 0, 0}; pg8::StaticOrder S; S.init(NTOK, DM, G, bx);
        EpiRes E{XA, XA + (size_t)NTOK_P * DM, XA, MOD + NMODC + 5 * 2048, nullptr, nullptr, nullptr, nullptr, ROWSS + 3 * NTOK}; pg8::gemm_phase<EpiRes>(lds, g, S, E); }
    SEAM(11);
    if (IN(12)) final_rows(XA, ROWSS + 3 * NTOK, args.in[22], args.out, gw, NGW, lane);
#undef IN
#undef SEAM
#undef IDLE_FIRST
#undef W_IN
#undef W_OUT
#undef W_POOL
#undef W_M1
#undef W_M2
#undef Hb
#undef ZB
#undef LFb
#undef A2
#undef XA
#undef Ub
#undef MOD
#undef ROWSS
#undef SW
}

extern "C" void kernel_launch(void* const* d_in, const int* in_sizes, int n_in, void* d_out, int out_size, void* d_ws, size_t ws_size, hipStream_t stream) {
    static int grid = 0;
    if (grid == 0) {
        if (n_in != 23 || out_size != 18874368 || ws_size < WS_END) { fprintf(stderr, "kernel_launch: unexpected shapes (n_in %d out %d ws %zu)\n", n_in, out_size, ws_size); grid = -1; return; }
        int dev = 0, cus = 0;
        if (hipGetDevice(&dev) != hipSuccess || hipDeviceGetAttribute(&cus, hipDeviceAttributeMultiprocessorCount, dev) != hipSuccess) { grid = -1; return; }
        if (hipFuncSetAttribute((const void*)fwd_kernel, hipFuncAttributeMaxDynamicSharedMemorySize, LDS_BYTES) != hipSuccess) { fprintf(stderr, "kernel_launch: hipFuncSetAttribute failed\n"); grid = -1; return; }
        int per_cu = 0;
        if (hipOccupancyMaxActiveBlocksPerMultiprocessor(&per_cu, (const void*)fwd_kernel, NWAVES * 64, LDS_BYTES) != hipSuccess || per_cu < 1) fprintf(stderr, "kernel_launch: occupancy query says %d\n", per_cu);
        (void)hipGetLastError();
        grid = cus;
    }
    if (grid < 0) return;
    (void)hipMemsetAsync((char*)d_ws + WS_CTL, 0, CTL_ZERO_BYTES, stream);
    Args a{};
    for (int i = 0; i < 23; ++i) a.in[i] = (const float*)d_in[i];
    a.out = (float*)d_out; a.ws = (unsigned char*)d_ws;
#if MK_PER_PHASE
    for (int p = 0; p < N_PHASES; ++p) { a.ph_lo = p; a.ph_hi = p + 1; hipLaunchKernelGGL(fwd_kernel, dim3(grid), dim3(NWAVES * 64), LDS_BYTES, stream, a);
        if (p == REP_PHASE) hipLaunchKernelGGL(fwd_kernel, dim3(grid), dim3(NWAVES * 64), LDS_BYTES, stream, a); }
#else
    a.ph_lo = 0; a.ph_hi = N_PHASES;
    hipLaunchKernelGGL(fwd_kernel, dim3(grid), dim3(NWAVES * 64), LDS_BYTES, stream, a);
#endif
}
```

Before: 1.387 ms.

## Split HGRN2 sample scans into four segments with a state-fixup pass

```diff
diff --git a/kernel.hip b/kernel.hip
--- a/kernel.hip
+++ b/kernel.hip
@@ -33,6 +33,7 @@
 __device__ __forceinline__ float bflo(unsigned u) { return __uint_as_float(u << 16); }
 __device__ __forceinline__ float bfhi(unsigned u) { return __uint_as_float(u & 0xffff0000u); }
 __device__ __forceinline__ float siluf(float x) { return x / (1.f + __expf(-x)); }
+__device__ __forceinline__ int lane_id() { int l; asm volatile("v_mbcnt_lo_u32_b32 %0, -1, 0\n\tv_mbcnt_hi_u32_b32 %0, -1, %0" : "=v"(l)); return l; }
 __device__ __forceinline__ float wave_sum(float v) {
 #pragma unroll
     for (int o = 1; o < 64; o <<= 1) v += __shfl_xor(v, o);
@@ -182,7 +183,9 @@
 constexpr size_t WS_A2 = 384 * MiB;
 constexpr size_t WS_XA = 408 * MiB;
 constexpr size_t WS_U = 456 * MiB;
-constexpr size_t WS_END = 552 * MiB;
+constexpr size_t WS_SEND = 552 * MiB;
+constexpr size_t WS_LSEG = 560 * MiB;
+constexpr size_t WS_END = 561 * MiB;
 constexpr int CW_BAR = 1024;
 
 constexpr int RING_BYTES = 131072, LDSCTL_OFF = RING_BYTES, MISC_OFF = LDSCTL_OFF + 320, LDS_BYTES = 147456;
@@ -582,17 +585,120 @@
     u32x4 p; p.x = cvtpk(x[8 * s], x[8 * s + 1]); p.y = cvtpk(x[8 * s + 2], x[8 * s + 3]); p.z = cvtpk(x[8 * s + 4], x[8 * s + 5]); p.w = cvtpk(x[8 * s + 6], x[8 * s + 7]);
     return __builtin_bit_cast(bf16x8, p);
 }
+struct HgRegs { f32x4 lf[4]; u32x2 qv[4], iv[4]; };
+__device__ __forceinline__ void hg_load(HgRegs& R, const float* LF, const bf16_t* ZB, int rowbase, int dir, int hh, int cg, int tg, int ch) {
+#pragma unroll
+    for (int jj = 0; jj < 4; ++jj) { const int j = 4 * tg + jj;
+        const int row = rowbase + (dir == 0 ? 32 * ch + j : 32 * (7 - ch) + 31 - j);
+        R.lf[jj] = *(const f32x4*)(LF + (size_t)row * 2048 + dir * 1024 + hh * 128 + 4 * cg);
+        R.qv[jj] = *(const u32x2*)(ZB + (size_t)row * IN_AB + C_HQ + hh * 128 + 4 * cg);
+        R.iv[jj] = *(const u32x2*)(ZB + (size_t)row * IN_AB + C_HI + hh * 128 + 4 * cg); }
+}
+__device__ __forceinline__ void hg_chunk(const HgRegs& R, f32x16 (&S)[4], f32x4& ltot, LAS unsigned char* L, float* OUT, int rowbase, int dir, int hh, int ch,
+                                         int cg, int tg, int r32, int hi, int e0) {
+    f32x4 cb[4]; cb[0] = R.lf[0]; cb[1] = cb[0] + R.lf[1]; cb[2] = cb[1] + R.lf[2]; cb[3] = cb[2] + R.lf[3];
+    *(LAS f32x4*)(L + HG_GT + (tg * 128 + 4 * cg) * 4) = cb[3];
+    __syncthreads();
+    f32x4 off = {0.f, 0.f, 0.f, 0.f}, bm = off, bl = off;
+#pragma unroll
+    for (int g = 0; g < 8; ++g) { const f32x4 t4 = *(const LAS f32x4*)(L + HG_GT + (g * 128 + 4 * cg) * 4); if (g < tg) off += t4; if (g < 4) bm += t4; bl += t4; }
+    ltot += bl;
+    f32x4 em, elm;
+#pragma unroll
+    for (int c = 0; c < 4; ++c) { em[c] = __expf(bm[c]); elm[c] = __expf(bl[c] - bm[c]); }
+    if (tg == 0) { f32x4 av;
+#pragma unroll
+        for (int c = 0; c < 4; ++c) av[c] = __expf(bl[c]);
+        *(LAS f32x4*)(L + HG_A + 16 * cg) = av; }
+    float kS_[4][4], iv_[4][4];
+#pragma unroll
+    for (int jj = 0; jj < 4; ++jj) {
+        const int j = 4 * tg + jj;
+        const float q4[4] = {bflo(R.qv[jj].x), bfhi(R.qv[jj].x), bflo(R.qv[jj].y), bfhi(R.qv[jj].y)};
+        iv_[jj][0] = bflo(R.iv[jj].x); iv_[jj][1] = bfhi(R.iv[jj].x); iv_[jj][2] = bflo(R.iv[jj].y); iv_[jj][3] = bfhi(R.iv[jj].y);
+        float qI[4], qS[4], kI[4];
+#pragma unroll
+        for (int c = 0; c < 4; ++c) {
+            const float b = off[c] + cb[jj][c];
+            const float E1 = __expf(fminf(fmaxf(b - bm[c], -80.f), 80.f)), R1 = 1.f / E1;
+            const float kk = 1.f - __expf(R.lf[jj][c]);
+            qI[c] = q4[c] * E1; qS[c] = qI[c] * em[c];
+            kI[c] = kk * R1; kS_[jj][c] = kI[c] * elm[c];
+        }
+        u32x2 w; w.x = cvtpk(qI[0], qI[1]); w.y = cvtpk(qI[2], qI[3]);
+        *(LAS u32x2*)(L + HG_QI + (j * HG_ROW + 4 * cg) * 2) = w;
+        w.x = cvtpk(kI[0], kI[1]); w.y = cvtpk(kI[2], kI[3]);
+        *(LAS u32x2*)(L + HG_KI + (j * HG_ROW + 4 * cg) * 2) = w;
+        w.x = cvtpk(qS[0], qS[1]); w.y = cvtpk(qS[2], qS[3]);
+        *(LAS u32x2*)(L + HG_QS + (j * HG_ROW + (4 * cg & ~31) + kpos(4 * cg & 31)) * 2) = w;
+    }
+    {
+        const int p0 = kpos(4 * tg);
+#pragma unroll
+        for (int c = 0; c < 4; ++c) { u32x2 w; w.x = cvtpk(kS_[0][c], kS_[1][c]); w.y = cvtpk(kS_[2][c], kS_[3][c]);
+            *(LAS u32x2*)(L + HG_KST + ((4 * cg + c) * HG_TROW + p0) * 2) = w;
+            w.x = cvtpk(iv_[0][c], iv_[1][c]); w.y = cvtpk(iv_[2][c], iv_[3][c]);
+            *(LAS u32x2*)(L + HG_IT + ((4 * cg + c) * HG_TROW + p0) * 2) = w; }
+    }
+    __syncthreads();
+    f32x16 x;
+#pragma unroll
+    for (int i = 0; i < 16; ++i) x[i] = 0.f;
+#pragma unroll
+    for (int ks = 0; ks < 8; ++ks) {
+        const bf16x8 fa = *(const LAS bf16x8*)(L + HG_KI + (r32 * HG_ROW + 16 * ks + 8 * hi) * 2);
+        const bf16x8 fb = *(const LAS bf16x8*)(L + HG_QI + (r32 * HG_ROW + 16 * ks + 8 * hi) * 2);
+        x = MFMA32(fa, fb, x);
+    }
+#pragma unroll
+    for (int i = 0; i < 16; ++i) x[i] = (crow(i, hi) <= r32) ? x[i] : 0.f;
+    f32x16 y;
+#pragma unroll
+    for (int i = 0; i < 16; ++i) y[i] = 0.f;
+    bf16x8 fi[2];
+#pragma unroll
+    for (int ks = 0; ks < 2; ++ks) {
+        fi[ks] = *(const LAS bf16x8*)(L + HG_IT + ((e0 + r32) * HG_TROW + 16 * ks + 8 * hi) * 2);
+        y = MFMA32(fi[ks], pack8(x, ks), y);
+    }
+#pragma unroll
+    for (int db = 0; db < 4; ++db)
+#pragma unroll
+        for (int ks = 0; ks < 2; ++ks) {
+            const bf16x8 fq_ = *(const LAS bf16x8*)(L + HG_QS + (r32 * HG_ROW + 32 * db + 16 * ks + 8 * hi) * 2);
+            y = MFMA32(pack8(S[db], ks), fq_, y);
+        }
+    {
+        const int row = rowbase + (dir == 0 ? 32 * ch + r32 : 32 * (7 - ch) + 31 - r32);
+        float* op = OUT + (size_t)row * 1024 + hh * 128 + e0 + 4 * hi;
+#pragma unroll
+        for (int g4 = 0; g4 < 4; ++g4) *(f32x4*)(op + 8 * g4) = (f32x4){y[4 * g4], y[4 * g4 + 1], y[4 * g4 + 2], y[4 * g4 + 3]};
+    }
+#pragma unroll
+    for (int db = 0; db < 4; ++db) {
+#pragma unroll
+        for (int g4 = 0; g4 < 4; ++g4) { const f32x4 a4 = *(const LAS f32x4*)(L + HG_A + (32 * db + 8 * g4 + 4 * hi) * 4);
+#pragma unroll
+            for (int c = 0; c < 4; ++c) S[db][4 * g4 + c] *= a4[c]; }
+#pragma unroll
+        for (int ks = 0; ks < 2; ++ks) {
+            const bf16x8 fk = *(const LAS bf16x8*)(L + HG_KST + ((32 * db + r32) * HG_TROW + 16 * ks + 8 * hi) * 2);
+            S[db] = MFMA32(fk, fi[ks], S[db]);
+        }
+    }
+}
 __device__ __forceinline__ void hgrn_task(const Args& a, LAS unsigned char* lds0, int task, int tid) {
-    const bool samp = task < 16;
-    const int bb = samp ? task >> 3 : (task - 16) >> 3, hh = task & 7;
-    const int rowbase = samp ? NTOK_P + bb * SEQ_S : bb * SEQ_P, NCH = samp ? SEQ_S / 32 : SEQ_P / 32;
+    const bool samp = task < 64;
+    const int bb = samp ? task >> 5 : (task - 64) >> 3, hh = samp ? (task >> 2) & 7 : task & 7, seg = task & 3;
+    const int rowbase = samp ? NTOK_P + bb * SEQ_S + seg * 256 : bb * SEQ_P;
     const int dir = tid >> 8, tl = tid & 255, lane = tid & 63, wq = (tid >> 6) & 3, r32 = lane & 31, hi = lane >> 5;
     LAS unsigned char* L = lds0 + dir * HG_SEQ_BYTES;
     const bf16_t* ZB = (const bf16_t*)(a.ws + WS_ZB); const float* LF = (const float*)(a.ws + WS_LF);
     float* OUT = (float*)(a.ws + (dir == 0 ? WS_OF : WS_OB));
     const int cg = tl & 31, tg = tl >> 5, e0 = 32 * wq;
     f32x16 S[4];
-    if (samp) { const float* s0 = a.in[4 + dir] + (size_t)(bb * 8 + hh) * 16384;
+    const bool has_init = samp && (dir == 0 ? seg == 0 : seg == 3);
+    if (has_init) { const float* s0 = a.in[4 + dir] + (size_t)(bb * 8 + hh) * 16384;
 #pragma unroll
         for (int db = 0; db < 4; ++db)
 #pragma unroll
@@ -603,111 +709,132 @@
 #pragma unroll
             for (int i = 0; i < 16; ++i) S[db][i] = 0.f;
     }
-    f32x4 lf[4]; u32x2 qv[4], iv[4];
-#define HG_LOAD(ch) do { _Pragma("unroll") for (int jj = 0; jj < 4; ++jj) { const int j = 4 * tg + jj; \
-        const int row = rowbase + (dir == 0 ? 32 * (ch) + j : 32 * (NCH - 1 - (ch)) + 31 - j); \
-        lf[jj] = *(const f32x4*)(LF + (size_t)row * 2048 + dir * 1024 + hh * 128 + 4 * cg); \
-        qv[jj] = *(const u32x2*)(ZB + (size_t)row * IN_AB + C_HQ + hh * 128 + 4 * cg); \
-        iv[jj] = *(const u32x2*)(ZB + (size_t)row * IN_AB + C_HI + hh * 128 + 4 * cg); } } while (0)
-    HG_LOAD(0);
-    for (int ch = 0; ch < NCH; ++ch) {
+    f32x4 ltot = {0.f, 0.f, 0.f, 0.f};
+    HgRegs RA, RB;
+    hg_load(RA, LF, ZB, rowbase, dir, hh, cg, tg, 0);
+    hg_load(RB, LF, ZB, rowbase, dir, hh, cg, tg, 1);
+#pragma unroll 1
+    for (int ch = 0; ch < 8; ch += 2) {
+        hg_chunk(RA, S, ltot, L, OUT, rowbase, dir, hh, ch, cg, tg, r32, hi, e0);
+        if (ch + 2 < 8) hg_load(RA, LF, ZB, rowbase, dir, hh, cg, tg, ch + 2);
+        hg_chunk(RB, S, ltot, L, OUT, rowbase, dir, hh, ch + 1, cg, tg, r32, hi, e0);
+        if (ch + 3 < 8) hg_load(RB, LF, ZB, rowbase, dir, hh, cg, tg, ch + 3);
+    }
+    if (!samp) { float* so = a.out + (dir == 0 ? 14680064 : 16777216) + (size_t)(bb * 8 + hh) * 16384;
+#pragma unroll
+        for (int db = 0; db < 4; ++db)
+#pragma unroll
+            for (int i = 0; i < 16; ++i) so[(size_t)(32 * db + crow(i, hi)) * 128 + e0 + r32] = S[db][i];
+    } else {
+        const size_t sidx = (size_t)(((bb * 8 + hh) * 2 + dir) * 4 + seg);
+        float* so = (float*)(a.ws + WS_SEND) + sidx * 16384;
+#pragma unroll
+        for (int db = 0; db < 4; ++db)
+#pragma unroll
+            for (int i = 0; i < 16; ++i) so[(size_t)(32 * db + crow(i, hi)) * 128 + e0 + r32] = S[db][i];
+        if (tg == 0) *(f32x4*)((float*)(a.ws + WS_LSEG) + sidx * 128 + 4 * cg) = ltot;
+    }
+    __syncthreads();
+}
+constexpr int FX_QS = 0, FX_GT = 32 * HG_ROW * 2, FX_DIR_BYTES = FX_GT + 4096, FX_Z = 2 * FX_DIR_BYTES, FX_ZROW = 132, FX_RED = FX_Z + 32 * FX_ZROW * 4, FX_BYTES = FX_RED + 512;
+__device__ __forceinline__ void hgfix_task(const Args& a, LAS unsigned char* lds0, int task, int tid) {
+    const int bb = task >> 5, hh = (task >> 2) & 7, seg = task & 3;
+    const int rowbase = NTOK_P + bb * SEQ_S + seg * 256;
+    const int dir = tid >> 8, tl = tid & 255, lane = tid & 63, wq = (tid >> 6) & 3, r32 = lane & 31, hi = lane >> 5;
+    LAS unsigned char* L = lds0 + dir * FX_DIR_BYTES;
+    const bf16_t* ZB = (const bf16_t*)(a.ws + WS_ZB); const float* LF = (const float*)(a.ws + WS_LF);
+    const float* OIN = (const float*)(a.ws + (dir == 0 ? WS_OF : WS_OB));
+    bf16_t* A2 = (bf16_t*)(a.ws + WS_A2);
+    const int cg = tl & 31, tg = tl >> 5, e0 = 32 * wq;
+    const size_t sbase = (size_t)((bb * 8 + hh) * 2 + dir) * 4;
+    const float* SEND = (const float*)(a.ws + WS_SEND); const float* LSEG = (const float*)(a.ws + WS_LSEG);
+    f32x16 S[4];
+#pragma unroll
+    for (int db = 0; db < 4; ++db)
+#pragma unroll
+        for (int i = 0; i < 16; ++i) S[db][i] = 0.f;
+    const int nfold = dir == 0 ? seg : 3 - seg;
+    for (int f = 0; f < nfold; ++f) { const int j = dir == 0 ? f : 3 - f;
+        const float* sp = SEND + (sbase + j) * 16384; const float* lp = LSEG + (sbase + j) * 128;
+#pragma unroll
+        for (int db = 0; db < 4; ++db)
+#pragma unroll
+            for (int g4 = 0; g4 < 4; ++g4) { const f32x4 l4 = *(const f32x4*)(lp + 32 * db + 8 * g4 + 4 * hi);
+#pragma unroll
+                for (int c = 0; c < 4; ++c) { const int i = 4 * g4 + c; S[db][i] = S[db][i] * __expf(l4[c]) + sp[(size_t)(32 * db + crow(i, hi)) * 128 + e0 + r32]; } }
+    }
+    bf16x8 sf[4][2];
+#pragma unroll
+    for (int db = 0; db < 4; ++db)
+#pragma unroll
+        for (int ks = 0; ks < 2; ++ks) sf[db][ks] = pack8(S[db], ks);
+    f32x4 run = {0.f, 0.f, 0.f, 0.f}, ltot = {0.f, 0.f, 0.f, 0.f};
+    if (dir == 1) ltot = *(const f32x4*)(LSEG + (sbase + seg) * 128 + 4 * cg);
+    const f32x4 gn0 = *(const f32x4*)(a.in[16] + e0 + 4 * hi), gn1 = *(const f32x4*)(a.in[16] + e0 + 4 * hi + 8), gn2 = *(const f32x4*)(a.in[16] + e0 + 4 * hi + 16), gn3 = *(const f32x4*)(a.in[16] + e0 + 4 * hi + 24);
+#pragma unroll 1
+    for (int ch = 0; ch < 8; ++ch) {
+        f32x4 lf[4]; u32x2 qv[4];
+#pragma unroll
+        for (int jj = 0; jj < 4; ++jj) { const int row = rowbase + 32 * ch + 4 * tg + jj;
+            lf[jj] = *(const f32x4*)(LF + (size_t)row * 2048 + dir * 1024 + hh * 128 + 4 * cg);
+            qv[jj] = *(const u32x2*)(ZB + (size_t)row * IN_AB + C_HQ + hh * 128 + 4 * cg); }
         f32x4 cb[4]; cb[0] = lf[0]; cb[1] = cb[0] + lf[1]; cb[2] = cb[1] + lf[2]; cb[3] = cb[2] + lf[3];
-        *(LAS f32x4*)(L + HG_GT + (tg * 128 + 4 * cg) * 4) = cb[3];
+        *(LAS f32x4*)(L + FX_GT + (tg * 128 + 4 * cg) * 4) = cb[3];
         __syncthreads();
-        f32x4 off = {0.f, 0.f, 0.f, 0.f}, bm = off, bl = off;
-#pragma unroll
-        for (int g = 0; g < 8; ++g) { const f32x4 t4 = *(const LAS f32x4*)(L + HG_GT + (g * 128 + 4 * cg) * 4); if (g < tg) off += t4; if (g < 4) bm += t4; bl += t4; }
-        f32x4 em, elm;
-#pragma unroll
-        for (int c = 0; c < 4; ++c) { em[c] = __expf(bm[c]); elm[c] = __expf(bl[c] - bm[c]); }
-        if (tg == 0) { f32x4 av;
-#pragma unroll
-            for (int c = 0; c < 4; ++c) av[c] = __expf(bl[c]);
-            *(LAS f32x4*)(L + HG_A + 16 * cg) = av; }
-        float kI_[4][4], kS_[4][4], iv_[4][4];
-#pragma unroll
-        for (int jj = 0; jj < 4; ++jj) {
-            const int j = 4 * tg + jj;
+        f32x4 off = {0.f, 0.f, 0.f, 0.f}, bl = off;
+#pragma unroll
+        for (int g = 0; g < 8; ++g) { const f32x4 t4 = *(const LAS f32x4*)(L + FX_GT + (g * 128 + 4 * cg) * 4); if (g < tg) off += t4; bl += t4; }
+#pragma unroll
+        for (int jj = 0; jj < 4; ++jj) { const int j = 4 * tg + jj;
             const float q4[4] = {bflo(qv[jj].x), bfhi(qv[jj].x), bflo(qv[jj].y), bfhi(qv[jj].y)};
-            iv_[jj][0] = bflo(iv[jj].x); iv_[jj][1] = bfhi(iv[jj].x); iv_[jj][2] = bflo(iv[jj].y); iv_[jj][3] = bfhi(iv[jj].y);
-            float qI[4], qS[4];
-#pragma unroll
-            for (int c = 0; c < 4; ++c) {
-                const float b = off[c] + cb[jj][c];
-                const float E1 = __expf(fminf(fmaxf(b - bm[c], -80.f), 80.f)), R1 = 1.f / E1;
-                const float kk = 1.f - __expf(lf[jj][c]);
-                qI[c] = q4[c] * E1; qS[c] = qI[c] * em[c];
-                kI_[jj][c] = kk * R1; kS_[jj][c] = kI_[jj][c] * elm[c];
-            }
-            u32x2 w; w.x = cvtpk(qI[0], qI[1]); w.y = cvtpk(qI[2], qI[3]);
-            *(LAS u32x2*)(L + HG_QI + (j * HG_ROW + 4 * cg) * 2) = w;
-            w.x = cvtpk(kI_[jj][0], kI_[jj][1]); w.y = cvtpk(kI_[jj][2], kI_[jj][3]);
-            *(LAS u32x2*)(L + HG_KI + (j * HG_ROW + 4 * cg) * 2) = w;
-            w.x = cvtpk(qS[0], qS[1]); w.y = cvtpk(qS[2], qS[3]);
-            *(LAS u32x2*)(L + HG_QS + (j * HG_ROW + (4 * cg & ~31) + kpos(4 * cg & 31)) * 2) = w;
-        }
-        {
-            const int p0 = kpos(4 * tg);
-#pragma unroll
-            for (int c = 0; c < 4; ++c) { u32x2 w; w.x = cvtpk(kS_[0][c], kS_[1][c]); w.y = cvtpk(kS_[2][c], kS_[3][c]);
-                *(LAS u32x2*)(L + HG_KST + ((4 * cg + c) * HG_TROW + p0) * 2) = w;
-                w.x = cvtpk(iv_[0][c], iv_[1][c]); w.y = cvtpk(iv_[2][c], iv_[3][c]);
-                *(LAS u32x2*)(L + HG_IT + ((4 * cg + c) * HG_TROW + p0) * 2) = w; }
-        }
-        if (ch + 1 < NCH) HG_LOAD(ch + 1);
+            float qB[4];
+#pragma unroll
+            for (int c = 0; c < 4; ++c) { const float incl = run[c] + off[c] + cb[jj][c];
+                const float B = dir == 0 ? incl : ltot[c] - (incl - lf[jj][c]);
+                qB[c] = q4[c] * __expf(B); }
+            u32x2 w; w.x = cvtpk(qB[0], qB[1]); w.y = cvtpk(qB[2], qB[3]);
+            *(LAS u32x2*)(L + FX_QS + (j * HG_ROW + (4 * cg & ~31) + kpos(4 * cg & 31)) * 2) = w; }
+        run += bl;
         __syncthreads();
-        f32x16 x;
-#pragma unroll
-        for (int i = 0; i < 16; ++i) x[i] = 0.f;
-#pragma unroll
-        for (int ks = 0; ks < 8; ++ks) {
-            const bf16x8 fa = *(const LAS bf16x8*)(L + HG_KI + (r32 * HG_ROW + 16 * ks + 8 * hi) * 2);
-            const bf16x8 fb = *(const LAS bf16x8*)(L + HG_QI + (r32 * HG_ROW + 16 * ks + 8 * hi) * 2);
-            x = MFMA32(fa, fb, x);
-        }
-#pragma unroll
-        for (int i = 0; i < 16; ++i) x[i] = (crow(i, hi) <= r32) ? x[i] : 0.f;
         f32x16 y;
 #pragma unroll
         for (int i = 0; i < 16; ++i) y[i] = 0.f;
-        bf16x8 fi[2];
-#pragma unroll
-        for (int ks = 0; ks < 2; ++ks) {
-            fi[ks] = *(const LAS bf16x8*)(L + HG_IT + ((e0 + r32) * HG_TROW + 16 * ks + 8 * hi) * 2);
-            y = MFMA32(fi[ks], pack8(x, ks), y);
-        }
-#pragma unroll
-        for (int db = 0; db < 4; ++db)
-#pragma unroll
-            for (int ks = 0; ks < 2; ++ks) {
-                const bf16x8 fq_ = *(const LAS bf16x8*)(L + HG_QS + (r32 * HG_ROW + 32 * db + 16 * ks + 8 * hi) * 2);
-                y = MFMA32(pack8(S[db], ks), fq_, y);
-            }
-        {
-            const int row = rowbase + (dir == 0 ? 32 * ch + r32 : 32 * (NCH - 1 - ch) + 31 - r32);
-            float* op = OUT + (size_t)row * 1024 + hh * 128 + e0 + 4 * hi;
-#pragma unroll
-            for (int g4 = 0; g4 < 4; ++g4) *(f32x4*)(op + 8 * g4) = (f32x4){y[4 * g4], y[4 * g4 + 1], y[4 * g4 + 2], y[4 * g4 + 3]};
-        }
-#pragma unroll
-        for (int db = 0; db < 4; ++db) {
-#pragma unroll
-            for (int g4 = 0; g4 < 4; ++g4) { const f32x4 a4 = *(const LAS f32x4*)(L + HG_A + (32 * db + 8 * g4 + 4 * hi) * 4);
-#pragma unroll
-                for (int c = 0; c < 4; ++c) S[db][4 * g4 + c] *= a4[c]; }
-#pragma unroll
-            for (int ks = 0; ks < 2; ++ks) {
-                const bf16x8 fk = *(const LAS bf16x8*)(L + HG_KST + ((32 * db + r32) * HG_TROW + 16 * ks + 8 * hi) * 2);
-                S[db] = MFMA32(fk, fi[ks], S[db]);
-            }
-        }
-    }
-#undef HG_LOAD
-    if (!samp) { float* so = a.out + (dir == 0 ? 14680064 : 16777216) + (size_t)(bb * 8 + hh) * 16384;
-#pragma unroll
-        for (int db = 0; db < 4; ++db)
-#pragma unroll
-            for (int i = 0; i < 16; ++i) so[(size_t)(32 * db + crow(i, hi)) * 128 + e0 + r32] = S[db][i];
+        if (nfold > 0) {
+#pragma unroll
+            for (int db = 0; db < 4; ++db)
+#pragma unroll
+                for (int ks = 0; ks < 2; ++ks) { const bf16x8 fq_ = *(const LAS bf16x8*)(L + FX_QS + (r32 * HG_ROW + 32 * db + 16 * ks + 8 * hi) * 2); y = MFMA32(sf[db][ks], fq_, y); }
+        }
+        const int row = rowbase + 32 * ch + r32;
+        const float* ip = OIN + (size_t)row * 1024 + hh * 128 + e0 + 4 * hi;
+        f32x4 z[4];
+#pragma unroll
+        for (int g4 = 0; g4 < 4; ++g4) z[g4] = *(const f32x4*)(ip + 8 * g4) + (f32x4){y[4 * g4], y[4 * g4 + 1], y[4 * g4 + 2], y[4 * g4 + 3]};
+        LAS float* Z = (LAS float*)(lds0 + FX_Z);
+        if (dir == 1) {
+#pragma unroll
+            for (int g4 = 0; g4 < 4; ++g4) *(LAS f32x4*)(Z + r32 * FX_ZROW + e0 + 4 * hi + 8 * g4) = z[g4]; }
+        __syncthreads();
+        float ssq = 0.f;
+        if (dir == 0) {
+#pragma unroll
+            for (int g4 = 0; g4 < 4; ++g4) { z[g4] += *(const LAS f32x4*)(Z + r32 * FX_ZROW + e0 + 4 * hi + 8 * g4); ssq += (z[g4].x * z[g4].x + z[g4].y * z[g4].y) + (z[g4].z * z[g4].z + z[g4].w * z[g4].w); }
+            ssq += __shfl_xor(ssq, 32);
+            if (hi == 0) ((LAS float*)(lds0 + FX_RED))[wq * 32 + r32] = ssq;
+        }
+        __syncthreads();
+        if (dir == 0) {
+            const LAS float* red = (const LAS float*)(lds0 + FX_RED);
+            const float tot = (red[r32] + red[32 + r32]) + (red[64 + r32] + red[96 + r32]);
+            const float rstd = rsqrtf(tot * (1.f / 128.f) + EPS);
+            const bf16_t* hgp = ZB + (size_t)row * IN_AB + C_HG + hh * 128 + e0 + 4 * hi;
+            bf16_t* op = A2 + (size_t)row * DM + 1024 + hh * 128 + e0 + 4 * hi;
+            const f32x4 gn[4] = {gn0, gn1, gn2, gn3};
+#pragma unroll
+            for (int g4 = 0; g4 < 4; ++g4) { const u32x2 raw = *(const u32x2*)(hgp + 8 * g4);
+                const f32x4 o = z[g4] * rstd * gn[g4] * (f32x4){bflo(raw.x), bfhi(raw.x), bflo(raw.y), bfhi(raw.y)};
+                u32x2 w; w.x = cvtpk(o.x, o.y); w.y = cvtpk(o.z, o.w); *(u32x2*)(op + 8 * g4) = w; }
+        }
     }
     __syncthreads();
 }
@@ -844,9 +971,10 @@
     extern __shared__ __attribute__((aligned(16))) unsigned char lds_raw[];
     LAS unsigned char* lds = (LAS unsigned char*)lds_raw;
     volatile LAS unsigned* MISC = (volatile LAS unsigned*)(lds + MISC_OFF);
-    const int tid = threadIdx.x, lane = tid & 63, wave = __builtin_amdgcn_readfirstlane(tid >> 6);
+    const int tid = threadIdx.x, wave = __builtin_amdgcn_readfirstlane(tid >> 6);
     const int G = gridDim.x, bx = blockIdx.x;
     const int gw = bx * NWAVES + wave, NGW = G * NWAVES;
+#define lane lane_id()
     gu32* ctl = (gu32*)(args.ws + WS_CTL);
     for (int u = tid; u < (LDS_BYTES - LDSCTL_OFF) / 4; u += NWAVES * 64) ((LAS unsigned*)(lds + LDSCTL_OFF))[u] = 0u;
     __syncthreads();
@@ -884,16 +1012,14 @@
         const int f = IDLE_FIRST(624); if (bx >= f) bg_transposes(args, lds, R_OUT, R_M2_0, (bx - f) * NWAVES + wave, (G - f) * NWAVES, wave, lane); }
     SEAM(2);
     if (IN(3)) {
-        for (int row = gw; row < NTOK; row += NGW) post_token(args, row, lane);
-        for (int it = gw; it < 1024; it += NGW) cache_item(args, it, lane);
-        __syncthreads();
-        for (int task = bx; task < 144; task += G) hgrn_task(args, lds, task, tid);
-        if (G > 144) { if (bx >= 144) bg_transposes(args, lds, R_M2_0, R_POOL, (bx - 144) * NWAVES + wave, (G - 144) * NWAVES, wave, lane); }
-        else bg_transposes(args, lds, R_M2_0, R_POOL, gw, NGW, wave, lane);
+        if (bx < 192) hgrn_task(args, lds, bx, tid);
+        else { const int w = (bx - 192) * NWAVES + wave, nw = (G - 192) * NWAVES;
+            for (int row = w; row < NTOK; row += nw) post_token(args, row, lane);
+            for (int it = w; it < 1024; it += nw) cache_item(args, it, lane); }
     }
     SEAM(3);
     if (IN(4)) {
-        for (int u = bx; u < 192; u += G) {
+        if (bx < 192) { const int u = bx;
             const bf16_t *Q, *K, *V; bf16_t* O; int seq;
             if (u < 64) { const int b = u >> 5, h = (u >> 2) & 7, qb = u & 3; const size_t row0 = NTOK_P + b * SEQ_S + qb * 256;
                 Q = (const bf16_t*)(args.ws + WS_QN) + row0 * 1024 + h * 128; O = A2 + row0 * DM + h * 128;
@@ -903,10 +1029,9 @@
                 K = (const bf16_t*)(args.ws + WS_KP) + (size_t)(b * 2 + (h >> 2)) * 256 * 128; V = (const bf16_t*)(args.ws + WS_VP) + (size_t)(b * 2 + (h >> 2)) * 256 * 128; seq = 256; }
             att::attn_dense_body(Q, K, V, O, seq, (char*)lds_raw);
         }
-        {
-            const int nfree = G > 192 ? G - 192 : G, fb = G > 192 ? bx - 192 : bx;
-            if (fb >= 0) for (int row = fb * NWAVES + wave; row < NTOK; row += nfree * NWAVES) combine_token(args, row, lane);
-        }
+        if (bx >= 192) { for (int t = bx - 192; t < 64; t += G - 192) hgfix_task(args, lds, t, tid);
+            for (int row = (bx - 192) * NWAVES + wave; row < NTOK_P; row += (G - 192) * NWAVES) combine_token(args, row, lane); }
+        else if (bx >= 64) bg_transposes(args, lds, R_M2_0, R_POOL, (bx - 64) * NWAVES + wave, 128 * NWAVES, wave, lane);
     }
     SEAM(4);
     if (IN(5)) { pg8::Gemm g{A2, W_OUT, NTOK, DM, 2048, 2048, 2048, 0, 0}; pg8::StaticOrder S; S.init(NTOK, DM, G, bx);
@@ -935,6 +1060,7 @@
 #undef IN
 #undef SEAM
 #undef IDLE_FIRST
+#undef lane
 #undef W_IN
 #undef W_OUT
 #undef W_POOL
@@ -961,6 +1087,7 @@
         int per_cu = 0;
         if (hipOccupancyMaxActiveBlocksPerMultiprocessor(&per_cu, (const void*)fwd_kernel, NWAVES * 64, LDS_BYTES) != hipSuccess || per_cu < 1) fprintf(stderr, "kernel_launch: occupancy query says %d\n", per_cu);
         (void)hipGetLastError();
+        if (cus != 256) { fprintf(stderr, "kernel_launch: built for a 256-CU device, found %d CUs\n", cus); grid = -1; return; }
         grid = cus;
     }
     if (grid < 0) return;
```

Measured after the change: 1.323 ms. -4.6%, faster.
